# Performance work log

Hardware: AMD Instinct MI355X
Metric: run time of the kernel (lower is better)

## Reference

```python
"""Hybrid streaming-encoder trunk: DEPTH layers of a Griffin-style parallel-branch mixer
(chunked relative-bias attention + chunked gMLP spatial gating) followed by a SwiGLU FFN,
with pre-RMSNorm, plain residual adds and a final RMSNorm.

Inputs : x (BATCH, SEQ, D_MODEL) float32 plus per-layer parameters stacked on a leading DEPTH axis.
Output : (BATCH, SEQ, D_MODEL).
"""
import jax, jax.numpy as jnp
from jax import lax
import numpy as np

D_MODEL = 1024
BATCH = 4
SEQ = 4096
DEPTH = 2

CHUNK = 64
LEFT_CHUNKS = 8
BAND = (LEFT_CHUNKS + 1) * CHUNK
ATT_HEADS = 8
ATT_HEAD_DIM = 64
ATT_WIDTH = ATT_HEADS * ATT_HEAD_DIM
MAX_REL_DIST = 128
SGU_CHUNK = 128
SGU_GROUPS = 4
SGU_WIDTH = 512
SGU_GROUP_DIM = SGU_WIDTH // SGU_GROUPS
N_BRANCHES = 2
IN_WIDTH = 3 * ATT_WIDTH + 2 * SGU_WIDTH + N_BRANCHES * D_MODEL
D_FF = -(-(8 * D_MODEL) // (3 * 256)) * 256
EPS = 1e-6


def rmsnorm(x, g):
    xf = x.astype(jnp.float32)
    xf = xf * lax.rsqrt(jnp.mean(xf * xf, axis=-1, keepdims=True) + EPS)
    return (xf * g.astype(jnp.float32)).astype(x.dtype)


def layernorm(x, g, b):
    xf = x.astype(jnp.float32)
    mu = jnp.mean(xf, axis=-1, keepdims=True)
    var = jnp.mean(jnp.square(xf - mu), axis=-1, keepdims=True)
    y = (xf - mu) * lax.rsqrt(var + EPS) * g.astype(jnp.float32) + b.astype(jnp.float32)
    return y.astype(x.dtype)


def chunked_rel_attention(q, k, v, rel_bias):
    """q,k,v: (B, S, H, Dh); rel_bias: (H, 2*MAX_REL_DIST+1). Each chunk attends to its own
    chunk and the LEFT_CHUNKS previous chunks via a gathered key band. Returns (B, S, H*Dh)."""
    B, S, H, Dh = q.shape
    nc = S // CHUNK
    pad = LEFT_CHUNKS * CHUNK
    qc = q.reshape(B, nc, CHUNK, H, Dh)
    kp = jnp.pad(k, ((0, 0), (pad, 0), (0, 0), (0, 0)))
    vp = jnp.pad(v, ((0, 0), (pad, 0), (0, 0), (0, 0)))
    band_idx = jnp.arange(nc)[:, None] * CHUNK + jnp.arange(BAND)[None, :]
    kb = kp[:, band_idx]
    vb = vp[:, band_idx]
    scores = jnp.einsum('bcqhd,bckhd->bhcqk', qc, kb).astype(jnp.float32) * (Dh ** -0.5)
    q_pos = pad + jnp.arange(CHUNK)
    k_pos = jnp.arange(BAND)
    rel = jnp.clip(q_pos[:, None] - k_pos[None, :], -MAX_REL_DIST, MAX_REL_DIST) + MAX_REL_DIST
    bias = rel_bias.astype(jnp.float32)[:, rel]
    scores = scores + bias[None, :, None, :, :]
    key_chunk = jnp.arange(nc)[:, None] - LEFT_CHUNKS + (k_pos // CHUNK)[None, :]
    valid = key_chunk >= 0
    scores = jnp.where(valid[None, None, :, None, :], scores, jnp.float32(-1e30))
    probs = jax.nn.softmax(scores, axis=-1).astype(v.dtype)
    out = jnp.einsum('bhcqk,bckhd->bcqhd', probs, vb)
    return out.reshape(B, S, H * Dh)


def spatial_gating(u, v, ln_g, ln_b, w_s, b_s):
    """gMLP spatial gating over chunks of SGU_CHUNK positions: u * (W_s LN(v) + b), with W_s a
    lower-triangular (diagonal included) position-mixing matrix per channel group.
    u, v: (B, S, SGU_WIDTH); w_s: (G, T, T) [to, from]; b_s: (G, T)."""
    B, S, _ = v.shape
    ng = S // SGU_CHUNK
    v = layernorm(v, ln_g, ln_b)
    vg = v.reshape(B, ng, SGU_CHUNK, SGU_GROUPS, SGU_GROUP_DIM)
    causal = jnp.tril(jnp.ones((SGU_CHUNK, SGU_CHUNK), dtype=bool))
    w = jnp.where(causal[None], w_s, jnp.zeros_like(w_s))
    mixed = jnp.einsum('gts,bnsgd->bntgd', w, vg) + b_s.T[None, None, :, :, None]
    return u * mixed.reshape(B, S, SGU_WIDTH)


def setup_inputs(seed: int = 0) -> dict:
    key = jax.random.key(seed)
    ks = jax.random.split(key, 16)
    f32 = jnp.float32

    def nrm(k, shape, scale):
        return jax.random.normal(k, shape, f32) * scale

    x = nrm(ks[0], (BATCH, SEQ, D_MODEL), 1.0)
    norm_mix = 1.0 + nrm(ks[1], (DEPTH, D_MODEL), 0.02)
    w_in = nrm(ks[2], (DEPTH, D_MODEL, IN_WIDTH), D_MODEL ** -0.5)
    att_rel_bias = nrm(ks[3], (DEPTH, ATT_HEADS, 2 * MAX_REL_DIST + 1), 0.1)
    sgu_norm_gain = 1.0 + nrm(ks[4], (DEPTH, SGU_WIDTH), 0.02)
    sgu_norm_bias = nrm(ks[5], (DEPTH, SGU_WIDTH), 0.02)
    sgu_w = nrm(ks[6], (DEPTH, SGU_GROUPS, SGU_CHUNK, SGU_CHUNK), 0.5 * SGU_CHUNK ** -0.5)
    sgu_b = 1.0 + nrm(ks[7], (DEPTH, SGU_GROUPS, SGU_CHUNK), 0.02)
    w_br_att = nrm(ks[8], (DEPTH, ATT_WIDTH, D_MODEL), ATT_WIDTH ** -0.5)
    w_br_sgu = nrm(ks[9], (DEPTH, SGU_WIDTH, D_MODEL), SGU_WIDTH ** -0.5)
    b_gate = nrm(ks[10], (DEPTH, N_BRANCHES, D_MODEL), 0.02)
    w_out = nrm(ks[11], (DEPTH, D_MODEL, D_MODEL), D_MODEL ** -0.5)
    norm_ffn = 1.0 + nrm(ks[12], (DEPTH, D_MODEL), 0.02)
    w_ffn_in = nrm(ks[13], (DEPTH, D_MODEL, 2 * D_FF), D_MODEL ** -0.5)
    w_ffn_out = nrm(ks[14], (DEPTH, D_FF, D_MODEL), D_FF ** -0.5)
    norm_final = 1.0 + nrm(ks[15], (D_MODEL,), 0.02)
    return {"x": x, "norm_mix": norm_mix, "w_in": w_in, "att_rel_bias": att_rel_bias,
            "sgu_norm_gain": sgu_norm_gain, "sgu_norm_bias": sgu_norm_bias,
            "sgu_w": sgu_w, "sgu_b": sgu_b, "w_br_att": w_br_att, "w_br_sgu": w_br_sgu,
            "b_gate": b_gate, "w_out": w_out, "norm_ffn": norm_ffn,
            "w_ffn_in": w_ffn_in, "w_ffn_out": w_ffn_out, "norm_final": norm_final}


def reference(x, norm_mix, w_in, att_rel_bias, sgu_norm_gain, sgu_norm_bias, sgu_w, sgu_b,
              w_br_att, w_br_sgu, b_gate, w_out, norm_ffn, w_ffn_in, w_ffn_out, norm_final):
    B, S, D = x.shape
    h = x
    for l in range(DEPTH):
        xn = rmsnorm(h, norm_mix[l])
        proj = xn @ w_in[l]
        q, k, v, u, vs, gate_logits = jnp.split(
            proj, np.cumsum([ATT_WIDTH, ATT_WIDTH, ATT_WIDTH, SGU_WIDTH, SGU_WIDTH]).tolist(), axis=-1)
        q = q.reshape(B, S, ATT_HEADS, ATT_HEAD_DIM)
        k = k.reshape(B, S, ATT_HEADS, ATT_HEAD_DIM)
        v = v.reshape(B, S, ATT_HEADS, ATT_HEAD_DIM)
        att = chunked_rel_attention(q, k, v, att_rel_bias[l])
        sgu = spatial_gating(jax.nn.gelu(u), jax.nn.gelu(vs), sgu_norm_gain[l], sgu_norm_bias[l],
                             sgu_w[l], sgu_b[l])
        br_att = att @ w_br_att[l]
        br_sgu = sgu @ w_br_sgu[l]
        gates = jax.nn.sigmoid(gate_logits.reshape(B, S, N_BRANCHES, D) + b_gate[l])
        merged = gates[:, :, 0] * br_att + gates[:, :, 1] * br_sgu
        h = h + merged @ w_out[l]
        hn = rmsnorm(h, norm_ffn[l])
        g, up = jnp.split(hn @ w_ffn_in[l], 2, axis=-1)
        h = h + (jax.nn.silu(g) * up) @ w_ffn_out[l]
    return rmsnorm(h, norm_final)
```

## Files before the change

### kernel.hip

```cpp
#include <hip/hip_runtime.h>
#include <cstdio>
#include <cstdint>

#ifndef MK_LAUNCHES
#define MK_LAUNCHES 1
#endif

#define LAS __attribute__((address_space(3)))
#define GAS __attribute__((address_space(1)))
typedef unsigned short bf16_t;
typedef short bf16x8 __attribute__((ext_vector_type(8)));
typedef short s16x4 __attribute__((ext_vector_type(4)));
typedef float f32x2 __attribute__((ext_vector_type(2)));
typedef float f32x4 __attribute__((ext_vector_type(4)));
typedef float f32x16 __attribute__((ext_vector_type(16)));
typedef unsigned u32x2 __attribute__((ext_vector_type(2)));
typedef unsigned u32x4 __attribute__((ext_vector_type(4)));
typedef __bf16 bf16x2_t __attribute__((ext_vector_type(2)));
typedef _Float16 f16x2_t __attribute__((ext_vector_type(2)));

constexpr int M = 16384, D = 1024, SEQ = 4096, NBATCH = 4, DEPTH = 2;
constexpr int AW = 512, SW = 512, INW = 4608, DFF = 2816, NH = 8;
constexpr float EPS = 1e-6f;
constexpr float LOG2E = 1.4426950408889634f;
constexpr float QSCALE = 0.125f * LOG2E;
constexpr int NWAVES = 8, NTHREADS = 512;

constexpr size_t MiB = 1u << 20;
constexpr size_t WS_CTL = 0, CTL_ZERO_BYTES = 64 * 1024;
constexpr size_t WS_STATS = 1 * MiB;
constexpr size_t WS_SGWB = 1 * MiB + 512 * 1024;
constexpr size_t WS_R2 = 1 * MiB + 768 * 1024;
constexpr size_t WS_W = 2 * MiB, W_LAYER = 30 * MiB;
constexpr size_t W_IN = 0, W_BR = 9 * MiB, W_OUT = 11 * MiB, W_FI = 13 * MiB, W_FO = 24 * MiB;
constexpr size_t WS_XN = 64 * MiB;
constexpr size_t WS_Q = 96 * MiB, WS_K = 112 * MiB, WS_VT = 128 * MiB, WS_UG = 144 * MiB, WS_VGT = 160 * MiB, WS_G0 = 176 * MiB, WS_G1 = 208 * MiB;
constexpr size_t WS_MG = 96 * MiB;
constexpr size_t WS_ACT = 96 * MiB;
constexpr size_t WS_END = 240 * MiB;
constexpr int CW_BAR = 1024;

__device__ __forceinline__ unsigned pk_bf16(float lo, float hi) { f32x2 v = {lo, hi}; bf16x2_t b = __builtin_convertvector(v, bf16x2_t); return __builtin_bit_cast(unsigned, b); }
__device__ __forceinline__ unsigned pk_f16(float lo, float hi) { f32x2 v = {lo, hi}; f16x2_t b = __builtin_convertvector(v, f16x2_t); return __builtin_bit_cast(unsigned, b); }
__device__ __forceinline__ float bf_lo(unsigned w) { return __uint_as_float(w << 16); }
__device__ __forceinline__ float bf_hi(unsigned w) { return __uint_as_float(w & 0xffff0000u); }
__device__ __forceinline__ float h_lo(unsigned w) { f16x2_t h = __builtin_bit_cast(f16x2_t, w); return (float)h[0]; }
__device__ __forceinline__ float h_hi(unsigned w) { f16x2_t h = __builtin_bit_cast(f16x2_t, w); return (float)h[1]; }
__device__ __forceinline__ float fexp2(float x) { return __builtin_amdgcn_exp2f(x); }
__device__ __forceinline__ float frcp(float x) { return __builtin_amdgcn_rcpf(x); }
__device__ __forceinline__ float sigmoidf_(float z) { return frcp(1.f + fexp2(-LOG2E * z)); }
__device__ __forceinline__ float gelu_tanh(float x) { const float t = x * (1.f + 0.044715f * x * x) * (-2.302208198f); return x * frcp(1.f + fexp2(t)); }
__device__ __forceinline__ float wave_sum(float v) {
#pragma unroll
    for (int o = 1; o < 64; o <<= 1) v += __shfl_xor(v, o);
    return v;
}
__device__ __forceinline__ int crow(int r, int hi) { return (r & 3) + 8 * (r >> 2) + 4 * hi; }

namespace pg8 {
constexpr int BM = 256, BK = 64, HALF = 128, HTB = HALF * BK * 2, STAGE_BYTES = 8 * HTB;
__host__ __device__ __forceinline__ int lds_byte(int r, int c) { const int st = (r >> 4) * 2 + (c >> 5), rr = r & 15, cc = c & 31, ob = rr * 64 + cc * 2; return st * 1024 + (ob ^ (((ob >> 9) & 1) << 5)); }
__host__ __device__ __forceinline__ void stage_rc(int b, int& R, int& C) { const int st = b / 1024, sb = b % 1024, swz = sb ^ (((sb >> 9) & 1) << 5); R = (st >> 1) * 16 + swz / 64; C = (st & 1) * 32 + (swz % 64) / 2; }
__host__ __device__ __forceinline__ int perm32(int rho) { const int n = rho >> 4, i = rho & 15; return 8 * (i >> 2) + 4 * n + (i & 3); }

struct Unit { const char* A; const char* B; int kind, r0, c0; };

template <class Epi, class Sched>
__device__ __forceinline__ void gemm_phase(LAS unsigned char* lds, const int K, const Sched& S, const Epi& E) {
    int tid = threadIdx.x; asm volatile("" : "+v"(tid));
    const int wid = __builtin_amdgcn_readfirstlane(tid >> 6), lane = tid & 63, wr = wid >> 2, wc = wid & 3, fr = lane & 15, fq = lane >> 4;
    const int nt = K / BK;
    unsigned voffA[2], voffB[2];
#pragma unroll
    for (int i = 0; i < 2; ++i) { int R, C; stage_rc(tid * 16 + i * 8192, R, C); const int Rb = (R & ~31) + perm32(R & 31);
        voffA[i] = (unsigned)(R * K + C) * 2u; voffB[i] = (unsigned)(Rb * K + C) * 2u; }
    const size_t kstep = (size_t)(BK * 2);
    const size_t hstep = (size_t)HALF * K * 2;
    const unsigned ldsw = (unsigned)wid * 1024u;
    const int aoff = lds_byte(wr * 64 + fr, fq * 8), boff = lds_byte(wc * 32 + fr, fq * 8);
#define PG8_SA(b, h) (((b) * 2 + (h)) * HTB)
#define PG8_SB(b, h) ((4 + (b) * 2 + (h)) * HTB)
#define PG8_STAGE(bufoff, gbase, voff) do { _Pragma("unroll") for (int _i = 0; _i < 2; ++_i) \
        __builtin_amdgcn_global_load_lds((const unsigned*)((const char*)(gbase) + (voff)[_i]), (LAS unsigned*)(lds + (bufoff) + ldsw + _i * 8192), 16, 0, 0); } while (0)
#define PG8_LDA(dst, b, h) do { _Pragma("unroll") for (int m = 0; m < 4; ++m) _Pragma("unroll") for (int k = 0; k < 2; ++k) dst[m][k] = *(const LAS bf16x8*)(lds + PG8_SA(b, h) + aoff + m * 2048 + k * 1024); } while (0)
#define PG8_LDB(dst, b, h) do { _Pragma("unroll") for (int n = 0; n < 2; ++n) _Pragma("unroll") for (int k = 0; k < 2; ++k) dst[n][k] = *(const LAS bf16x8*)(lds + PG8_SB(b, h) + boff + n * 2048 + k * 1024); } while (0)
#define PG8_MMA(ai, bj, At, Bt) do { __builtin_amdgcn_s_setprio(1); _Pragma("unroll") for (int m = 0; m < 4; ++m) _Pragma("unroll") for (int n = 0; n < 2; ++n) _Pragma("unroll") for (int k = 0; k < 2; ++k) \
        acc[ai][bj][m][n] = __builtin_amdgcn_mfma_f32_16x16x32_bf16(Bt[n][k], At[m][k], acc[ai][bj][m][n], 0, 0, 0); __builtin_amdgcn_s_setprio(0); } while (0)
#define PG8_WAIT_V(n) asm volatile("s_waitcnt vmcnt(" #n ")" ::: "memory")
#define PG8_WAIT_L(n) asm volatile("s_waitcnt lgkmcnt(" #n ")" ::: "memory")
#define PG8_BAR __builtin_amdgcn_s_barrier()
#define PG8_SCHED __builtin_amdgcn_sched_barrier(0)
    Unit cur, nxt; int ui = 0;
    if (!S.next(0, cur)) return;
    f32x4 acc[2][2][4][2];
#pragma unroll
    for (int a = 0; a < 2; ++a)
#pragma unroll
        for (int b = 0; b < 2; ++b)
#pragma unroll
            for (int m = 0; m < 4; ++m)
#pragma unroll
                for (int n = 0; n < 2; ++n) acc[a][b][m][n] = (f32x4){0.f, 0.f, 0.f, 0.f};
    bf16x8 At[4][2], B0[2][2], B1[2][2];
    const char* cA = cur.A; const char* cB = cur.B;
    PG8_STAGE(PG8_SB(0, 0), cB, voffB); PG8_STAGE(PG8_SB(0, 1), cB + hstep, voffB); PG8_STAGE(PG8_SA(0, 0), cA, voffA); PG8_STAGE(PG8_SA(0, 1), cA + hstep, voffA);
    if (wr == 1) PG8_BAR;
    PG8_WAIT_V(2); PG8_BAR;
    PG8_STAGE(PG8_SB(1, 0), cB + kstep, voffB); PG8_STAGE(PG8_SA(1, 0), cA + kstep, voffA); PG8_STAGE(PG8_SB(1, 1), cB + hstep + kstep, voffB);
    PG8_WAIT_V(6); PG8_BAR;
    for (;;) {
        const bool has_next = S.next(ui + 1, nxt);
        const char* nA = has_next ? nxt.A : cA; const char* nB = has_next ? nxt.B : cB;
        for (int t = 0; t < nt; t += 2) {
            if (Epi::MID_T > 0 && t == Epi::MID_T) E.mid(acc, cur, wr, wc, fr, fq);
            const bool last = (t == nt - 2);
            const char* a1 = cA + (size_t)(t + 1) * kstep;
            const char* a2 = last ? nA : cA + (size_t)(t + 2) * kstep; const char* b2 = last ? nB : cB + (size_t)(t + 2) * kstep;
            const char* a3 = a2 + kstep; const char* b3 = b2 + kstep;
            PG8_LDB(B0, 0, 0); PG8_LDB(B1, 0, 1); PG8_SCHED; PG8_LDA(At, 0, 0); PG8_STAGE(PG8_SA(1, 1), a1 + hstep, voffA);
            PG8_WAIT_V(8); PG8_WAIT_L(0); PG8_BAR; PG8_MMA(0, 0, At, B0); PG8_MMA(0, 1, At, B1); PG8_BAR; PG8_SCHED;
            PG8_LDA(At, 0, 1); PG8_STAGE(PG8_SB(0, 0), b2, voffB); PG8_STAGE(PG8_SB(0, 1), b2 + hstep, voffB); PG8_STAGE(PG8_SA(0, 0), a2, voffA);
            PG8_WAIT_V(8); PG8_WAIT_L(0); PG8_BAR; PG8_MMA(1, 0, At, B0); PG8_MMA(1, 1, At, B1); PG8_BAR; PG8_SCHED;
            PG8_LDB(B0, 1, 0); PG8_LDB(B1, 1, 1); PG8_SCHED; PG8_LDA(At, 1, 0); PG8_STAGE(PG8_SA(0, 1), a2 + hstep, voffA);
            PG8_WAIT_V(8); PG8_WAIT_L(0); PG8_BAR; PG8_MMA(0, 0, At, B0); PG8_MMA(0, 1, At, B1); PG8_BAR; PG8_SCHED;
            PG8_LDA(At, 1, 1); PG8_STAGE(PG8_SB(1, 0), b3, voffB); PG8_STAGE(PG8_SB(1, 1), b3 + hstep, voffB); PG8_STAGE(PG8_SA(1, 0), a3, voffA);
            PG8_WAIT_V(8); PG8_WAIT_L(0); PG8_BAR; PG8_MMA(1, 0, At, B0); PG8_MMA(1, 1, At, B1); PG8_BAR; PG8_SCHED;
        }
        if (wr == 0) PG8_BAR;
        E(acc, cur, wr, wc, fr, fq);
        if (!has_next) break;
#pragma unroll
        for (int a = 0; a < 2; ++a)
#pragma unroll
            for (int b = 0; b < 2; ++b)
#pragma unroll
                for (int m = 0; m < 4; ++m)
#pragma unroll
                    for (int n = 0; n < 2; ++n) acc[a][b][m][n] = (f32x4){0.f, 0.f, 0.f, 0.f};
        cur = nxt; cA = nA; cB = nB; ++ui;
        if (wr == 1) PG8_BAR;
    }
    PG8_WAIT_V(0);
    PG8_BAR;
#undef PG8_SA
#undef PG8_SB
#undef PG8_STAGE
#undef PG8_LDA
#undef PG8_LDB
#undef PG8_MMA
#undef PG8_WAIT_V
#undef PG8_WAIT_L
#undef PG8_BAR
#undef PG8_SCHED
}
}
using pg8::Unit;

enum { K_Q = 0, K_K = 1, K_U = 2, K_G0 = 3, K_G1 = 4, K_VT = 5, K_VGT = 6 };

struct Epi1 {
    static constexpr int MID_T = 0;
    bf16_t *Q, *Kb, *VT, *UG, *VGT; unsigned short *G0, *G1; const float* bgate; f32x2* stats;
    __device__ __forceinline__ void mid(f32x4 (&)[2][2][4][2], const Unit&, int, int, int, int) const {}
    __device__ __forceinline__ void operator()(const f32x4 (&acc)[2][2][4][2], const Unit& u, int wr, int wc, int fr, int fq) const {
        const int kind = u.kind;
        const int rowb = u.r0 + wr * 64 + fr, colb = u.c0 + wc * 32 + 8 * fq;
        if (kind == K_Q || kind == K_K || kind == K_U) {
            bf16_t* O = kind == K_Q ? Q : (kind == K_K ? Kb : UG);
            const float sc = kind == K_Q ? QSCALE : 1.f;
#pragma unroll
            for (int ai = 0; ai < 2; ++ai)
#pragma unroll
                for (int m = 0; m < 4; ++m) { bf16_t* rowp = O + (size_t)(rowb + ai * 128 + m * 16) * 512 + colb;
#pragma unroll
                    for (int bj = 0; bj < 2; ++bj) { f32x4 v0 = acc[ai][bj][m][0], v1 = acc[ai][bj][m][1];
                        if (kind == K_U) {
#pragma unroll
                            for (int e = 0; e < 4; ++e) { v0[e] = gelu_tanh(v0[e]); v1[e] = gelu_tanh(v1[e]); } }
                        else { v0 = v0 * sc; v1 = v1 * sc; }
                        u32x4 w; w.x = pk_bf16(v0[0], v0[1]); w.y = pk_bf16(v0[2], v0[3]); w.z = pk_bf16(v1[0], v1[1]); w.w = pk_bf16(v1[2], v1[3]);
                        *(u32x4*)(rowp + bj * 128) = w; } }
        } else if (kind == K_G0 || kind == K_G1) {
            unsigned short* O = kind == K_G0 ? G0 : G1; const float* bg = bgate + (kind == K_G0 ? 0 : D);
            f32x4 bv[2][2];
#pragma unroll
            for (int bj = 0; bj < 2; ++bj) { bv[bj][0] = *(const f32x4*)(bg + colb + bj * 128); bv[bj][1] = *(const f32x4*)(bg + colb + bj * 128 + 4); }
#pragma unroll
            for (int ai = 0; ai < 2; ++ai)
#pragma unroll
                for (int m = 0; m < 4; ++m) { unsigned short* rowp = O + (size_t)(rowb + ai * 128 + m * 16) * 1024 + colb;
#pragma unroll
                    for (int bj = 0; bj < 2; ++bj) { f32x4 v0 = acc[ai][bj][m][0] + bv[bj][0], v1 = acc[ai][bj][m][1] + bv[bj][1];
#pragma unroll
                        for (int e = 0; e < 4; ++e) { v0[e] = sigmoidf_(v0[e]); v1[e] = sigmoidf_(v1[e]); }
                        u32x4 w; w.x = pk_f16(v0[0], v0[1]); w.y = pk_f16(v0[2], v0[3]); w.z = pk_f16(v1[0], v1[1]); w.w = pk_f16(v1[2], v1[3]);
                        *(u32x4*)(rowp + bj * 128) = w; } }
        } else if (kind == K_VT) {
            const int cb = u.c0 + wc * 32 + 16 * (fq >> 1) + 4 * (fq & 1);
#pragma unroll
            for (int ai = 0; ai < 2; ++ai)
#pragma unroll
                for (int m = 0; m < 4; ++m) { bf16_t* rowp = VT + (size_t)(rowb + ai * 128 + m * 16) * M + cb;
#pragma unroll
                    for (int bj = 0; bj < 2; ++bj) { const f32x4 v0 = acc[ai][bj][m][0], v1 = acc[ai][bj][m][1];
                        u32x2 w0, w1; w0.x = pk_bf16(v0[0], v0[1]); w0.y = pk_bf16(v0[2], v0[3]); w1.x = pk_bf16(v1[0], v1[1]); w1.y = pk_bf16(v1[2], v1[3]);
                        *(u32x2*)(rowp + bj * 128) = w0; *(u32x2*)(rowp + bj * 128 + 8) = w1; } }
        } else {
            const int slot = (u.r0 >> 8) * 2 + wr;
#pragma unroll
            for (int bj = 0; bj < 2; ++bj) {
                f32x4 s0 = (f32x4){0.f, 0.f, 0.f, 0.f}, s1 = s0, q0 = s0, q1 = s0;
#pragma unroll
                for (int ai = 0; ai < 2; ++ai)
#pragma unroll
                    for (int m = 0; m < 4; ++m) { f32x4 v0 = acc[ai][bj][m][0], v1 = acc[ai][bj][m][1];
#pragma unroll
                        for (int e = 0; e < 4; ++e) { v0[e] = gelu_tanh(v0[e]); v1[e] = gelu_tanh(v1[e]); }
                        s0 += v0; s1 += v1; q0 += v0 * v0; q1 += v1 * v1;
                        u32x4 w; w.x = pk_bf16(v0[0], v0[1]); w.y = pk_bf16(v0[2], v0[3]); w.z = pk_bf16(v1[0], v1[1]); w.w = pk_bf16(v1[2], v1[3]);
                        *(u32x4*)(VGT + (size_t)(rowb + ai * 128 + m * 16) * M + colb + bj * 128) = w; }
#pragma unroll
                for (int e = 0; e < 4; ++e) { float a = s0[e], b = q0[e], c = s1[e], d = q1[e];
#pragma unroll
                    for (int o = 1; o < 16; o <<= 1) { a += __shfl_xor(a, o); b += __shfl_xor(b, o); c += __shfl_xor(c, o); d += __shfl_xor(d, o); }
                    if (fr == 0) { stats[(size_t)(colb + bj * 128 + e) * 4 + slot] = (f32x2){a, b}; stats[(size_t)(colb + bj * 128 + 4 + e) * 4 + slot] = (f32x2){c, d}; } }
                asm volatile("" ::: "memory");
            }
        }
    }
};

struct Epi2 {
    static constexpr int MID_T = 8;
    const unsigned short *G0, *G1; bf16_t* MG;
    __device__ __forceinline__ void mid(f32x4 (&acc)[2][2][4][2], const Unit& u, int wr, int wc, int fr, int fq) const {
        int rowb = u.r0 + wr * 64 + fr, colb = u.c0 + wc * 32 + 8 * fq;
        asm volatile("" : "+v"(rowb), "+v"(colb));
#pragma unroll
        for (int ai = 0; ai < 2; ++ai)
#pragma unroll
            for (int m = 0; m < 4; ++m) { const size_t off = (size_t)(rowb + ai * 128 + m * 16) * 1024 + colb;
#pragma unroll
                for (int bj = 0; bj < 2; ++bj) { const u32x4 a = *(const u32x4*)(G0 + off + bj * 128), b = *(const u32x4*)(G1 + off + bj * 128);
                    f32x4 r0, r1;
                    r0[0] = h_lo(a.x) * frcp(h_lo(b.x)); r0[1] = h_hi(a.x) * frcp(h_hi(b.x)); r0[2] = h_lo(a.y) * frcp(h_lo(b.y)); r0[3] = h_hi(a.y) * frcp(h_hi(b.y));
                    r1[0] = h_lo(a.z) * frcp(h_lo(b.z)); r1[1] = h_hi(a.z) * frcp(h_hi(b.z)); r1[2] = h_lo(a.w) * frcp(h_lo(b.w)); r1[3] = h_hi(a.w) * frcp(h_hi(b.w));
                    acc[ai][bj][m][0] *= r0; acc[ai][bj][m][1] *= r1; }
                asm volatile("" ::: "memory"); }
    }
    __device__ __forceinline__ void operator()(const f32x4 (&acc)[2][2][4][2], const Unit& u, int wr, int wc, int fr, int fq) const {
        const int rowb = u.r0 + wr * 64 + fr, colb = u.c0 + wc * 32 + 8 * fq;
#pragma unroll
        for (int ai = 0; ai < 2; ++ai)
#pragma unroll
            for (int m = 0; m < 4; ++m) { const size_t off = (size_t)(rowb + ai * 128 + m * 16) * 1024 + colb;
#pragma unroll
                for (int bj = 0; bj < 2; ++bj) { const u32x4 b = *(const u32x4*)(G1 + off + bj * 128);
                    const f32x4 v0 = acc[ai][bj][m][0], v1 = acc[ai][bj][m][1];
                    u32x4 w; w.x = pk_bf16(v0[0] * h_lo(b.x), v0[1] * h_hi(b.x)); w.y = pk_bf16(v0[2] * h_lo(b.y), v0[3] * h_hi(b.y));
                    w.z = pk_bf16(v1[0] * h_lo(b.z), v1[1] * h_hi(b.z)); w.w = pk_bf16(v1[2] * h_lo(b.w), v1[3] * h_hi(b.w));
                    *(u32x4*)(MG + off + bj * 128) = w; }
                asm volatile("" ::: "memory"); }
    }
};

struct Epi3 {
    static constexpr int MID_T = 0;
    const float* base; float* out;
    __device__ __forceinline__ void mid(f32x4 (&)[2][2][4][2], const Unit&, int, int, int, int) const {}
    __device__ __forceinline__ void operator()(const f32x4 (&acc)[2][2][4][2], const Unit& u, int wr, int wc, int fr, int fq) const {
        const int rowb = u.r0 + wr * 64 + fr, colb = u.c0 + wc * 32 + 8 * fq;
#pragma unroll
        for (int ai = 0; ai < 2; ++ai)
#pragma unroll
            for (int m = 0; m < 4; ++m) { const size_t off = (size_t)(rowb + ai * 128 + m * 16) * D + colb;
#pragma unroll
                for (int bj = 0; bj < 2; ++bj) { const f32x4 b0 = *(const f32x4*)(base + off + bj * 128), b1 = *(const f32x4*)(base + off + bj * 128 + 4);
                    *(f32x4*)(out + off + bj * 128) = b0 + acc[ai][bj][m][0]; *(f32x4*)(out + off + bj * 128 + 4) = b1 + acc[ai][bj][m][1]; }
                asm volatile("" ::: "memory"); }
    }
};

struct Epi4 {
    static constexpr int MID_T = 0;
    bf16_t* ACT;
    __device__ __forceinline__ void mid(f32x4 (&)[2][2][4][2], const Unit&, int, int, int, int) const {}
    __device__ __forceinline__ void operator()(const f32x4 (&acc)[2][2][4][2], const Unit& u, int wr, int wc, int fr, int fq) const {
        const int rowb = u.r0 + wr * 64 + fr, colb = u.c0 + wc * 32 + 8 * fq;
#pragma unroll
        for (int ai = 0; ai < 2; ++ai)
#pragma unroll
            for (int m = 0; m < 4; ++m) { const f32x4 g0 = acc[ai][0][m][0], g1 = acc[ai][0][m][1], u0 = acc[ai][1][m][0], u1 = acc[ai][1][m][1]; f32x4 v0, v1;
#pragma unroll
                for (int e = 0; e < 4; ++e) { v0[e] = g0[e] * sigmoidf_(g0[e]) * u0[e]; v1[e] = g1[e] * sigmoidf_(g1[e]) * u1[e]; }
                u32x4 w; w.x = pk_bf16(v0[0], v0[1]); w.y = pk_bf16(v0[2], v0[3]); w.z = pk_bf16(v1[0], v1[1]); w.w = pk_bf16(v1[2], v1[3]);
                *(u32x4*)(ACT + (size_t)(rowb + ai * 128 + m * 16) * DFF + colb) = w; }
    }
};

struct Sched1 {
    const bf16_t* XN; const bf16_t* WT; int G, c;
    __device__ __forceinline__ bool next(int i, Unit& u) const {
        const int L = i * G + c; if (L >= 1152) return false;
        const int x = L & 7, off = L >> 3;
        if (off < 112) { const int pm = 8 * x + (off & 7), t = off >> 3;
            const int wt = t < 4 ? t : (t < 6 ? t + 2 : t + 4);
            u.A = (const char*)(XN + (size_t)pm * 256 * D); u.B = (const char*)(WT + (size_t)wt * 256 * D); u.r0 = pm * 256;
            if (t < 2) { u.kind = K_Q; u.c0 = t * 256; } else if (t < 4) { u.kind = K_K; u.c0 = (t - 2) * 256; } else if (t < 6) { u.kind = K_U; u.c0 = (t - 4) * 256; }
            else if (t < 10) { u.kind = K_G0; u.c0 = (t - 6) * 256; } else { u.kind = K_G1; u.c0 = (t - 10) * 256; }
        } else { const int o2 = off - 112, pn = 8 * x + (o2 & 7), w = o2 >> 3;
            const int wt = w < 2 ? 4 + w : 6 + w;
            u.A = (const char*)(WT + (size_t)wt * 256 * D); u.B = (const char*)(XN + (size_t)pn * 256 * D);
            u.kind = w < 2 ? K_VT : K_VGT; u.r0 = (w & 1) * 256; u.c0 = pn * 256; }
        return true;
    }
};
struct SchedN {
    const bf16_t* A; const bf16_t* Bt; int K, nN, cw, G, c;
    __device__ __forceinline__ bool next(int i, Unit& u) const {
        const int L = i * G + c; if (L >= 64 * nN) return false;
        const int x = L & 7, off = L >> 3, pm = 8 * x + (off & 7), pn = off >> 3;
        u.A = (const char*)(A + (size_t)pm * 256 * K); u.B = (const char*)(Bt + (size_t)pn * 256 * K); u.kind = 0; u.r0 = pm * 256; u.c0 = pn * cw; return true;
    }
};

#define XB_TMO      128
#define XB_XCNT(j)  (256  + 64 * (j))
#define XB_XSUB(j)  (1280 + 64 * (j))
#define XB_XGEN(j)  (2304 + 64 * (j))
#define XB_TOP      3328
#define XB_TOPGEN   3392
#define XCD_BAR_WORDS 3456
#define XB_SPIN_CAP (1u << 18)
__device__ __forceinline__ unsigned xb_ld(unsigned* p)              { return __hip_atomic_load(p, __ATOMIC_RELAXED, __HIP_MEMORY_SCOPE_AGENT); }
__device__ __forceinline__ unsigned xb_add(unsigned* p, unsigned v) { return __hip_atomic_fetch_add(p, v, __ATOMIC_RELAXED, __HIP_MEMORY_SCOPE_AGENT); }
__device__ __forceinline__ unsigned xb_xcc_id() { return (unsigned)__builtin_amdgcn_s_getreg((3 << 11) | 20) & 0xFu; }
#define XB_SPIN(cond, bar) do { unsigned _sp = 0; while (cond) { __builtin_amdgcn_s_sleep(1); \
    if ((++_sp & 255u) == 0u) { if (xb_ld(&(bar)[XB_TMO])) break; if (_sp > XB_SPIN_CAP) { atomicAdd(&(bar)[XB_TMO], 1u); break; } } } } while (0)
struct XcdBarrier { unsigned* bar; unsigned x; volatile LAS unsigned* st; };
__device__ __forceinline__ XcdBarrier xcd_barrier_post(unsigned* bar, volatile LAS unsigned* st) {
    XcdBarrier b; b.bar = bar; b.x = xb_xcc_id(); b.st = st;
    if (threadIdx.x == 0) (void)xb_add(&bar[XB_XCNT(b.x)], 1u);
    return b;
}
__device__ __forceinline__ void xcd_barrier_complete(unsigned* bar, unsigned x, unsigned& nloc, unsigned& nx) {
    const unsigned G = gridDim.x * gridDim.y * gridDim.z;
    unsigned sum, cnt, mine, sp = 0u;
    for (;;) {
        sum = 0u; cnt = 0u; mine = 0u;
#pragma unroll
        for (unsigned j = 0; j < 16; ++j) { const unsigned c = xb_ld(&bar[XB_XCNT(j)]); sum += c; cnt += (c > 0u) ? 1u : 0u; mine = (j == x) ? c : mine; }
        if (sum == G) break;
        __builtin_amdgcn_s_sleep(1);
        if ((++sp & 255u) == 0u) { if (xb_ld(&bar[XB_TMO])) break; if (sp > XB_SPIN_CAP) { atomicAdd(&bar[XB_TMO], 1u); break; } }
    }
    nloc = mine > 0u ? mine : 1u; nx = cnt > 0u ? cnt : 1u;
}
__device__ __forceinline__ void xcd_barrier(const XcdBarrier& b) {
    asm volatile("s_waitcnt vmcnt(0)" ::: "memory");
    __syncthreads();
    if (threadIdx.x == 0) {
        unsigned* bar = b.bar;
        __builtin_amdgcn_s_waitcnt(0);
        unsigned nloc = b.st[0], nx = b.st[1];
        if (nloc == 0u) { xcd_barrier_complete(bar, b.x, nloc, nx); b.st[0] = nloc; b.st[1] = nx; }
        const unsigned old = xb_add(&bar[XB_XSUB(b.x)], 1u);
        const unsigned gen = old / nloc;
        if (old + 1u == (gen + 1u) * nloc) {
            __builtin_amdgcn_fence(__ATOMIC_RELEASE, "agent");
            asm volatile("s_waitcnt vmcnt(0)" ::: "memory");
            const unsigned og = xb_add(&bar[XB_TOP], 1u);
            const unsigned tg = og / nx;
            if (og + 1u == (tg + 1u) * nx) xb_add(&bar[XB_TOPGEN], 1u);
            else XB_SPIN(xb_ld(&bar[XB_TOPGEN]) == tg, bar);
            __builtin_amdgcn_fence(__ATOMIC_ACQUIRE, "agent");
            xb_add(&bar[XB_XGEN(b.x)], 1u);
            asm volatile("s_waitcnt vmcnt(0)" ::: "memory");
        } else {
            XB_SPIN(xb_ld(&bar[XB_XGEN(b.x)]) == gen, bar);
            __builtin_amdgcn_fence(__ATOMIC_ACQUIRE, "agent");
            asm volatile("s_waitcnt vmcnt(0)" ::: "memory");
        }
    }
    __syncthreads();
}

struct Args { const float* in[16]; float* out; unsigned char* ws; int ph_lo, ph_hi; };

__device__ __forceinline__ void transpose_item(const float* W, int N, bf16_t* WT, int ldk, int koff, int k0, int n0, int drow0, LAS float* scr, int lane) {
#pragma unroll 8
    for (int i = 0; i < 32; ++i) { const int kk = 2 * i + (lane >> 5); scr[kk * 33 + (lane & 31)] = W[(size_t)(k0 + kk) * N + n0 + (lane & 31)]; }
    asm volatile("s_waitcnt lgkmcnt(0)" ::: "memory");
    const int c = lane & 7;
#pragma unroll
    for (int j = 0; j < 4; ++j) { const int n = (lane >> 3) + 8 * j; const LAS float* s = scr + (8 * c) * 33 + n;
        u32x4 o; o.x = pk_bf16(s[0 * 33], s[1 * 33]); o.y = pk_bf16(s[2 * 33], s[3 * 33]); o.z = pk_bf16(s[4 * 33], s[5 * 33]); o.w = pk_bf16(s[6 * 33], s[7 * 33]);
        *(u32x4*)(WT + (size_t)(drow0 + n) * ldk + koff + k0 + 8 * c) = o; }
    asm volatile("s_waitcnt lgkmcnt(0)" ::: "memory");
}
__device__ __forceinline__ void rms_row_bf16(const float* xrow, const float* g, bf16_t* orow, int lane) {
    const f32x4* xr = (const f32x4*)xrow + lane; const f32x4* gr = (const f32x4*)g + lane;
    f32x4 v[4]; float s = 0.f;
#pragma unroll
    for (int j = 0; j < 4; ++j) { v[j] = xr[64 * j]; s += (v[j].x * v[j].x + v[j].y * v[j].y) + (v[j].z * v[j].z + v[j].w * v[j].w); }
    const float r = 1.0f / sqrtf(wave_sum(s) * (1.f / D) + EPS);
    u32x2* o8 = (u32x2*)orow + lane;
#pragma unroll
    for (int j = 0; j < 4; ++j) { const f32x4 q = gr[64 * j]; u32x2 w; w.x = pk_bf16(v[j].x * r * q.x, v[j].y * r * q.y); w.y = pk_bf16(v[j].z * r * q.z, v[j].w * r * q.w); o8[64 * j] = w; }
}
__device__ __forceinline__ void rms_row_f32(const float* xrow, const float* g, float* orow, int lane) {
    const f32x4* xr = (const f32x4*)xrow + lane; const f32x4* gr = (const f32x4*)g + lane;
    f32x4 v[4]; float s = 0.f;
#pragma unroll
    for (int j = 0; j < 4; ++j) { v[j] = xr[64 * j]; s += (v[j].x * v[j].x + v[j].y * v[j].y) + (v[j].z * v[j].z + v[j].w * v[j].w); }
    const float r = 1.0f / sqrtf(wave_sum(s) * (1.f / D) + EPS);
    f32x4* o = (f32x4*)orow + lane;
#pragma unroll
    for (int j = 0; j < 4; ++j) { const f32x4 q = gr[64 * j]; o[64 * j] = v[j] * r * q; }
}

__device__ __forceinline__ void attn_unit(int b, int c, const bf16_t* Q, const bf16_t* Kb, const bf16_t* VT, bf16_t* AS, const float* relb, LAS float* tab, LAS unsigned char* qlds, int wid, int lane) {
    const int r32 = lane & 31, hi = lane >> 5;
    for (int i = lane; i < 257; i += 64) tab[i] = relb[wid * 257 + i] * LOG2E;
    const float c256 = relb[wid * 257 + 256] * LOG2E;
    const int t0 = b * SEQ + 64 * c;
#pragma unroll
    for (int qb = 0; qb < 2; ++qb)
#pragma unroll
        for (int d0 = 0; d0 < 4; ++d0) *(LAS bf16x8*)(qlds + (qb * 4 + d0) * 1024 + lane * 16) = *(const bf16x8*)(Q + (size_t)(t0 + 32 * qb + r32) * 512 + 64 * wid + 16 * d0 + 8 * hi);
    f32x16 o[2][2];
#pragma unroll
    for (int db = 0; db < 2; ++db)
#pragma unroll
        for (int qb = 0; qb < 2; ++qb)
#pragma unroll
            for (int r = 0; r < 16; ++r) o[db][qb][r] = 0.f;
    float mrun[2] = {-1e30f, -1e30f}, lrun[2] = {0.f, 0.f};
    const int kt0 = c >= 8 ? 0 : 8 - c;
    for (int kt = kt0; kt < 9; ++kt) {
        const int kbase = t0 - 512 + 64 * kt;
        bf16x8 kf[2][4];
#pragma unroll
        for (int kh = 0; kh < 2; ++kh)
#pragma unroll
            for (int d0 = 0; d0 < 4; ++d0) kf[kh][d0] = *(const bf16x8*)(Kb + (size_t)(kbase + 32 * kh + r32) * 512 + 64 * wid + 16 * d0 + 8 * hi);
        u32x4 pk[2][2][2];
        LAS unsigned char* qp = qlds + lane * 16; asm volatile("" : "+v"(qp));
#pragma unroll
        for (int qb = 0; qb < 2; ++qb) {
            f32x16 p0, p1;
            if (kt < 6) {
#pragma unroll
                for (int r = 0; r < 16; ++r) { p0[r] = c256; p1[r] = c256; }
            } else {
                const int base = 640 + 32 * qb + r32 - 64 * kt - 4 * hi;
#pragma unroll
                for (int r = 0; r < 16; ++r) { const int i0 = base - ((r & 3) + 8 * (r >> 2)); p0[r] = tab[i0 > 256 ? 256 : i0]; const int i1 = i0 - 32; p1[r] = tab[i1 > 256 ? 256 : i1]; }
            }
#pragma unroll
            for (int d0 = 0; d0 < 4; ++d0) { const bf16x8 qfr = *(const LAS bf16x8*)(qp + (qb * 4 + d0) * 1024);
                p0 = __builtin_amdgcn_mfma_f32_32x32x16_bf16(kf[0][d0], qfr, p0, 0, 0, 0); p1 = __builtin_amdgcn_mfma_f32_32x32x16_bf16(kf[1][d0], qfr, p1, 0, 0, 0); }
            float mx = fmaxf(p0[0], p1[0]);
#pragma unroll
            for (int r = 1; r < 16; ++r) mx = fmaxf(mx, fmaxf(p0[r], p1[r]));
            mx = fmaxf(mx, __shfl_xor(mx, 32));
            const float mnew = fmaxf(mrun[qb], mx), alpha = fexp2(mrun[qb] - mnew); mrun[qb] = mnew;
            float rs = 0.f;
#pragma unroll
            for (int r = 0; r < 16; ++r) { p0[r] = fexp2(p0[r] - mnew); p1[r] = fexp2(p1[r] - mnew); rs += p0[r] + p1[r]; }
            lrun[qb] = lrun[qb] * alpha + rs;
#pragma unroll
            for (int r = 0; r < 16; ++r) { o[0][qb][r] *= alpha; o[1][qb][r] *= alpha; }
#pragma unroll
            for (int s = 0; s < 2; ++s) {
                pk[qb][0][s] = (u32x4){pk_bf16(p0[8 * s], p0[8 * s + 1]), pk_bf16(p0[8 * s + 2], p0[8 * s + 3]), pk_bf16(p0[8 * s + 4], p0[8 * s + 5]), pk_bf16(p0[8 * s + 6], p0[8 * s + 7])};
                pk[qb][1][s] = (u32x4){pk_bf16(p1[8 * s], p1[8 * s + 1]), pk_bf16(p1[8 * s + 2], p1[8 * s + 3]), pk_bf16(p1[8 * s + 4], p1[8 * s + 5]), pk_bf16(p1[8 * s + 6], p1[8 * s + 7])};
            }
        }
#pragma unroll
        for (int db = 0; db < 2; ++db) {
            bf16x8 vf[2][2];
#pragma unroll
            for (int kh = 0; kh < 2; ++kh)
#pragma unroll
                for (int s = 0; s < 2; ++s) vf[kh][s] = *(const bf16x8*)(VT + (size_t)(64 * wid + 32 * db + r32) * M + kbase + 32 * kh + 16 * s + 8 * hi);
#pragma unroll
            for (int qb = 0; qb < 2; ++qb)
#pragma unroll
                for (int kh = 0; kh < 2; ++kh)
#pragma unroll
                    for (int s = 0; s < 2; ++s) o[db][qb] = __builtin_amdgcn_mfma_f32_32x32x16_bf16(vf[kh][s], __builtin_bit_cast(bf16x8, pk[qb][kh][s]), o[db][qb], 0, 0, 0);
        }
    }
#pragma unroll
    for (int qb = 0; qb < 2; ++qb) {
        const float l = lrun[qb] + __shfl_xor(lrun[qb], 32), inv = 1.0f / l;
        bf16_t* orow = AS + (size_t)(t0 + 32 * qb + r32) * D + 64 * wid + 4 * hi;
#pragma unroll
        for (int db = 0; db < 2; ++db)
#pragma unroll
            for (int g4 = 0; g4 < 4; ++g4) { u32x2 w; w.x = pk_bf16(o[db][qb][4 * g4] * inv, o[db][qb][4 * g4 + 1] * inv); w.y = pk_bf16(o[db][qb][4 * g4 + 2] * inv, o[db][qb][4 * g4 + 3] * inv);
                *(u32x2*)(orow + 32 * db + 8 * g4) = w; }
    }
}

__device__ __forceinline__ void sgu_unit(int n, int g, const bf16_t* VGT, const bf16_t* UG, const f32x2* stats, const bf16_t* SGWb, const float* R2, const float* bs, const float* lng, const float* lnb,
                                         bf16_t* AS, LAS f32x2* st, int tid, int wid, int lane) {
    const int r32 = lane & 31, hi = lane >> 5, tok0 = 128 * n;
    __syncthreads();
    if (tid < 128) { const f32x2* sp = stats + (size_t)(tok0 + tid) * 4; const f32x2 a = sp[0], b = sp[1], c = sp[2], d = sp[3];
        const float S = (a.x + b.x) + (c.x + d.x), Q2 = (a.y + b.y) + (c.y + d.y), mu = S * (1.f / SW), var = fmaxf(Q2 * (1.f / SW) - mu * mu, 0.f);
        st[tid] = (f32x2){mu, 1.0f / sqrtf(var + EPS)}; }
    __syncthreads();
    const int cb = wid >> 1;
    const bf16_t* vrow = VGT + (size_t)(128 * g + 32 * cb + r32) * M + tok0 + 8 * hi;
    for (int tbi = 0; tbi < 2; ++tbi) {
        const int tb = 2 * (wid & 1) + tbi;
        f32x16 acc;
#pragma unroll
        for (int r = 0; r < 16; ++r) acc[r] = 0.f;
        const bf16_t* wrow = SGWb + (size_t)(g * 128 + 32 * tb + r32) * 128 + 8 * hi;
        const int nsteps = 2 * (tb + 1);
        for (int s = 0; s < nsteps; ++s) {
            const u32x4 raw = *(const u32x4*)(vrow + 16 * s);
            const LAS f32x4* sp = (const LAS f32x4*)(st + 16 * s + 8 * hi);
            const f32x4 m01 = sp[0], m23 = sp[1], m45 = sp[2], m67 = sp[3];
            u32x4 a;
            a.x = pk_bf16((bf_lo(raw.x) - m01[0]) * m01[1], (bf_hi(raw.x) - m01[2]) * m01[3]);
            a.y = pk_bf16((bf_lo(raw.y) - m23[0]) * m23[1], (bf_hi(raw.y) - m23[2]) * m23[3]);
            a.z = pk_bf16((bf_lo(raw.z) - m45[0]) * m45[1], (bf_hi(raw.z) - m45[2]) * m45[3]);
            a.w = pk_bf16((bf_lo(raw.w) - m67[0]) * m67[1], (bf_hi(raw.w) - m67[2]) * m67[3]);
            const bf16x8 wf = *(const bf16x8*)(wrow + 16 * s);
            acc = __builtin_amdgcn_mfma_f32_32x32x16_bf16(__builtin_bit_cast(bf16x8, a), wf, acc, 0, 0, 0);
        }
        const int t = 32 * tb + r32;
        const float r2t = R2[g * 128 + t], bst = bs[g * 128 + t];
        const size_t tok = (size_t)(tok0 + t);
#pragma unroll
        for (int q4 = 0; q4 < 4; ++q4) { const int ch = 128 * g + 32 * cb + 8 * q4 + 4 * hi;
            const f32x4 lg = *(const f32x4*)(lng + ch), lb = *(const f32x4*)(lnb + ch);
            const u32x2 ug = *(const u32x2*)(UG + tok * 512 + ch);
            const float v0 = bf_lo(ug.x) * (lg[0] * acc[4 * q4] + lb[0] * r2t + bst), v1 = bf_hi(ug.x) * (lg[1] * acc[4 * q4 + 1] + lb[1] * r2t + bst);
            const float v2 = bf_lo(ug.y) * (lg[2] * acc[4 * q4 + 2] + lb[2] * r2t + bst), v3 = bf_hi(ug.y) * (lg[3] * acc[4 * q4 + 3] + lb[3] * r2t + bst);
            u32x2 w; w.x = pk_bf16(v0, v1); w.y = pk_bf16(v2, v3);
            *(u32x2*)(AS + tok * D + 512 + ch) = w; }
    }
}

constexpr int LDS_BYTES = 147456;
constexpr int MISC_OFF = 131072 + 320;

__global__ void __launch_bounds__(NTHREADS, 2) mega_fwd(Args args) {
    extern __shared__ __attribute__((aligned(16))) unsigned char lds_raw[];
    LAS unsigned char* lds = (LAS unsigned char*)lds_raw;
    volatile LAS unsigned* MISC = (volatile LAS unsigned*)(lds + MISC_OFF);
    const int tid = threadIdx.x, lane = tid & 63, wid = __builtin_amdgcn_readfirstlane(tid >> 6);
    const int G = gridDim.x, bx = blockIdx.x;
    const int vcu = (G % 8 == 0) ? (bx % 8) * (G / 8) + bx / 8 : bx;
    unsigned char* ws = args.ws;
    unsigned* ctl = (unsigned*)(ws + WS_CTL);
    for (int u = tid; u < (LDS_BYTES - 131072) / 4; u += NTHREADS) ((LAS unsigned*)(lds + 131072))[u] = 0u;
    __syncthreads();
    XcdBarrier bar; bar.bar = ctl + CW_BAR; bar.x = 0; bar.st = nullptr;
    if (MK_LAUNCHES == 1) bar = xcd_barrier_post(ctl + CW_BAR, MISC + 8);
    const int lo = args.ph_lo, hi_ = args.ph_hi;
#ifndef PH_MASK
#define PH_MASK 0x1ff
#endif
#define IN(k) (lo <= (k) && (k) < hi_)
#define PHON(j) ((PH_MASK >> (j)) & 1)
#define SEAM(k) do { if (MK_LAUNCHES == 1 && IN((k) + 1)) xcd_barrier(bar); } while (0)

    const float* x = args.in[0]; float* H = args.out;
#define P_XN   ((bf16_t*)(ws + WS_XN))
#define P_Q    ((bf16_t*)(ws + WS_Q))
#define P_K    ((bf16_t*)(ws + WS_K))
#define P_VT   ((bf16_t*)(ws + WS_VT))
#define P_UG   ((bf16_t*)(ws + WS_UG))
#define P_VGT  ((bf16_t*)(ws + WS_VGT))
#define P_G0   ((unsigned short*)(ws + WS_G0))
#define P_G1   ((unsigned short*)(ws + WS_G1))
#define P_MG   ((bf16_t*)(ws + WS_MG))
#define P_ACT  ((bf16_t*)(ws + WS_ACT))
#define P_STATS ((f32x2*)(ws + WS_STATS))
#define P_SGWB ((bf16_t*)(ws + WS_SGWB))
#define P_R2   ((float*)(ws + WS_R2))
    const int gw = vcu * NWAVES + wid, NGW = G * NWAVES;

    if (PHON(0) && IN(0)) {
        LAS float* scr = (LAS float*)(lds + wid * 16384);
        constexpr int I_IN = 16 * 144, I_BA = 8 * 32, I_BS = 8 * 32, I_OUT = 16 * 32, I_FI = 16 * 176, I_FO = 44 * 32, I_LAYER = I_IN + I_BA + I_BS + I_OUT + I_FI + I_FO;
        for (int it = gw; it < DEPTH * I_LAYER; it += NGW) {
            const int l = it / I_LAYER; int r = it % I_LAYER;
            unsigned char* wl = ws + WS_W + (size_t)l * W_LAYER;
            if (r < I_IN) { const int kb = r / 144, nb = r % 144; transpose_item(args.in[2] + (size_t)l * D * INW, INW, (bf16_t*)(wl + W_IN), D, 0, 64 * kb, 32 * nb, 32 * nb, scr, lane); continue; } r -= I_IN;
            if (r < I_BA) { const int kb = r / 32, nb = r % 32; transpose_item(args.in[8] + (size_t)l * AW * D, D, (bf16_t*)(wl + W_BR), D, 0, 64 * kb, 32 * nb, 32 * nb, scr, lane); continue; } r -= I_BA;
            if (r < I_BS) { const int kb = r / 32, nb = r % 32; transpose_item(args.in[9] + (size_t)l * SW * D, D, (bf16_t*)(wl + W_BR), D, 512, 64 * kb, 32 * nb, 32 * nb, scr, lane); continue; } r -= I_BS;
            if (r < I_OUT) { const int kb = r / 32, nb = r % 32; transpose_item(args.in[11] + (size_t)l * D * D, D, (bf16_t*)(wl + W_OUT), D, 0, 64 * kb, 32 * nb, 32 * nb, scr, lane); continue; } r -= I_OUT;
            if (r < I_FI) { const int kb = r / 176, nb = r % 176, n0 = 32 * nb;
                const int nn = n0 < DFF ? n0 : n0 - DFF, drow = 256 * (nn / 128) + (nn % 128) + (n0 < DFF ? 0 : 128);
                transpose_item(args.in[13] + (size_t)l * D * 2 * DFF, 2 * DFF, (bf16_t*)(wl + W_FI), D, 0, 64 * kb, n0, drow, scr, lane); continue; } r -= I_FI;
            { const int kb = r / 32, nb = r % 32; transpose_item(args.in[14] + (size_t)l * DFF * D, D, (bf16_t*)(wl + W_FO), DFF, 0, 64 * kb, 32 * nb, 32 * nb, scr, lane); }
        }
        for (int row = gw; row < DEPTH * 4 * 128; row += NGW) { const int t = row & 127; const float* wr_ = args.in[6] + (size_t)row * 128;
            const float a = (lane <= t) ? wr_[lane] : 0.f, b = (lane + 64 <= t) ? wr_[lane + 64] : 0.f;
            P_SGWB[(size_t)row * 128 + lane] = (bf16_t)(pk_bf16(a, 0.f) & 0xffffu); P_SGWB[(size_t)row * 128 + lane + 64] = (bf16_t)(pk_bf16(b, 0.f) & 0xffffu);
            const float s = wave_sum(a + b); if (lane == 0) P_R2[row] = s; }
        for (int m = gw; m < M; m += NGW) rms_row_bf16(x + (size_t)m * D, args.in[1], P_XN + (size_t)m * D, lane);
        SEAM(0);
    }
    for (int l = 0; l < DEPTH; ++l) {
        const int pb = 1 + 8 * l;
        unsigned char* wl = ws + WS_W + (size_t)l * W_LAYER;
        if (PHON(1) && IN(pb + 0)) {
            Sched1 S{P_XN, (const bf16_t*)(wl + W_IN), G, bx};
            Epi1 E{P_Q, P_K, P_VT, P_UG, P_VGT, P_G0, P_G1, args.in[10] + (size_t)l * 2 * D, P_STATS};
            pg8::gemm_phase<Epi1, Sched1>(lds, D, S, E);
            SEAM(pb + 0);
        }
        if (PHON(2) && IN(pb + 1)) {
            int tid = threadIdx.x; asm volatile("" : "+v"(tid));
            const int lane = tid & 63, wid = __builtin_amdgcn_readfirstlane(tid >> 6);
            for (int uu = vcu; uu < 256; uu += G) attn_unit(uu >> 6, uu & 63, P_Q, P_K, P_VT, P_XN, args.in[3] + (size_t)l * NH * 257, (LAS float*)(lds + wid * 2048), lds + 65536 + wid * 8192, wid, lane);
            for (int uu = vcu; uu < 512; uu += G) sgu_unit(uu >> 2, uu & 3, P_VGT, P_UG, P_STATS, P_SGWB + (size_t)l * 4 * 128 * 128, P_R2 + l * 512, args.in[7] + l * 512, args.in[4] + l * SW, args.in[5] + l * SW,
                                                           P_XN, (LAS f32x2*)(lds + 32768), tid, wid, lane);
            SEAM(pb + 1);
        }
        if (PHON(3) && IN(pb + 2)) {
            SchedN S{P_XN, (const bf16_t*)(wl + W_BR), D, 4, 256, G, bx};
            Epi2 E{P_G0, P_G1, P_MG};
            pg8::gemm_phase<Epi2, SchedN>(lds, D, S, E);
            SEAM(pb + 2);
        }
        if (PHON(4) && IN(pb + 3)) {
            SchedN S{P_MG, (const bf16_t*)(wl + W_OUT), D, 4, 256, G, bx};
            Epi3 E{l == 0 ? x : (const float*)H, H};
            pg8::gemm_phase<Epi3, SchedN>(lds, D, S, E);
            SEAM(pb + 3);
        }
        if (PHON(5) && IN(pb + 4)) {
            int lane = threadIdx.x & 63; asm volatile("" : "+v"(lane));
            for (int m = gw; m < M; m += NGW) rms_row_bf16(H + (size_t)m * D, args.in[12] + l * D, P_XN + (size_t)m * D, lane);
            SEAM(pb + 4);
        }
        if (PHON(6) && IN(pb + 5)) {
            SchedN S{P_XN, (const bf16_t*)(wl + W_FI), D, 22, 128, G, bx};
            Epi4 E{P_ACT};
            pg8::gemm_phase<Epi4, SchedN>(lds, D, S, E);
            SEAM(pb + 5);
        }
        if (PHON(7) && IN(pb + 6)) {
            SchedN S{P_ACT, (const bf16_t*)(wl + W_FO), DFF, 4, 256, G, bx};
            Epi3 E{H, H};
            pg8::gemm_phase<Epi3, SchedN>(lds, DFF, S, E);
            SEAM(pb + 6);
        }
        if (PHON(8) && IN(pb + 7)) {
            int lane = threadIdx.x & 63; asm volatile("" : "+v"(lane));
            if (l + 1 < DEPTH) { for (int m = gw; m < M; m += NGW) rms_row_bf16(H + (size_t)m * D, args.in[1] + (l + 1) * D, P_XN + (size_t)m * D, lane); SEAM(pb + 7); }
            else { for (int m = gw; m < M; m += NGW) rms_row_f32(H + (size_t)m * D, args.in[15], H + (size_t)m * D, lane); }
        }
    }
#undef IN
#undef SEAM
}

extern "C" void kernel_launch(void* const* d_in, const int* in_sizes, int n_in, void* d_out, int out_size, void* d_ws, size_t ws_size, hipStream_t stream) {
    static int grid = 0;
    if (grid == 0) {
        if (n_in != 16 || out_size != M * D || ws_size < WS_END) { fprintf(stderr, "kernel_launch: unexpected shapes (n_in %d, out %d, ws %zu)\n", n_in, out_size, ws_size); grid = -1; return; }
        int dev = 0, cus = 0, per_cu = 0;
        if (hipGetDevice(&dev) != hipSuccess || hipDeviceGetAttribute(&cus, hipDeviceAttributeMultiprocessorCount, dev) != hipSuccess) { grid = -1; return; }
        if (hipFuncSetAttribute((const void*)mega_fwd, hipFuncAttributeMaxDynamicSharedMemorySize, LDS_BYTES) != hipSuccess) { fprintf(stderr, "kernel_launch: hipFuncSetAttribute failed\n"); grid = -1; return; }
        if (hipOccupancyMaxActiveBlocksPerMultiprocessor(&per_cu, (const void*)mega_fwd, NTHREADS, LDS_BYTES) != hipSuccess || per_cu < 1) { fprintf(stderr, "kernel_launch: occupancy query says %d blocks per CU\n", per_cu); (void)hipGetLastError(); grid = -1; return; }
        grid = cus;
    }
    if (grid < 0) return;
    (void)hipMemsetAsync((char*)d_ws + WS_CTL, 0, CTL_ZERO_BYTES, stream);
    Args a{};
    for (int i = 0; i < 16; ++i) a.in[i] = (const float*)d_in[i];
    a.out = (float*)d_out; a.ws = (unsigned char*)d_ws;
    constexpr int NPH = 1 + 8 * DEPTH;
    if (MK_LAUNCHES == 1) { a.ph_lo = 0; a.ph_hi = NPH; hipLaunchKernelGGL(mega_fwd, dim3(grid), dim3(NTHREADS), LDS_BYTES, stream, a); }
    else for (int p = 0; p < NPH; ++p) { a.ph_lo = p; a.ph_hi = p + 1; hipLaunchKernelGGL(mega_fwd, dim3(grid), dim3(NTHREADS), LDS_BYTES, stream, a); }
}
```

Before: 1.341 ms.

## Store Q/K/V/VG in MFMA-fragment tiled layouts and restructure attention/SGU units

The QKV and SGU projection epilogues now write Q, K, V^T and VG^T in fragment-tiled layouts, and UG uses a padded row stride. This lets attention and SGU load MFMA operands with contiguous per-lane vector reads. Attention prefetches the next K tile, vectorizes the relative-bias table lookup, and uses a lazy max-rescale threshold instead of rescaling on every tile. SGU becomes per-wave tasks. Probe macros for repeating phases are added but default off. The trade-off is more workspace and more complex index math in the epilogues.

Result: faster. 1.307 ms (-2.5%).

```diff
diff --git a/kernel.hip b/kernel.hip
--- a/kernel.hip
+++ b/kernel.hip
@@ -4,6 +4,16 @@
 
 #ifndef MK_LAUNCHES
 #define MK_LAUNCHES 1
+#endif
+
+#ifndef PROBE_REP
+#define PROBE_REP (-1)
+#endif
+#ifndef PROBE_SUB
+#define PROBE_SUB 0
+#endif
+#ifndef PROBE_BARS
+#define PROBE_BARS 0
 #endif
 
 #define LAS __attribute__((address_space(3)))
@@ -25,6 +35,7 @@
 constexpr float LOG2E = 1.4426950408889634f;
 constexpr float QSCALE = 0.125f * LOG2E;
 constexpr int NWAVES = 8, NTHREADS = 512;
+constexpr int KP = 576;
 
 constexpr size_t MiB = 1u << 20;
 constexpr size_t WS_CTL = 0, CTL_ZERO_BYTES = 64 * 1024;
@@ -34,10 +45,10 @@
 constexpr size_t WS_W = 2 * MiB, W_LAYER = 30 * MiB;
 constexpr size_t W_IN = 0, W_BR = 9 * MiB, W_OUT = 11 * MiB, W_FI = 13 * MiB, W_FO = 24 * MiB;
 constexpr size_t WS_XN = 64 * MiB;
-constexpr size_t WS_Q = 96 * MiB, WS_K = 112 * MiB, WS_VT = 128 * MiB, WS_UG = 144 * MiB, WS_VGT = 160 * MiB, WS_G0 = 176 * MiB, WS_G1 = 208 * MiB;
+constexpr size_t WS_Q = 96 * MiB, WS_K = 112 * MiB, WS_VT = 128 * MiB, WS_UG = 144 * MiB, WS_VGT = 162 * MiB, WS_G0 = 184 * MiB, WS_G1 = 216 * MiB;
 constexpr size_t WS_MG = 96 * MiB;
 constexpr size_t WS_ACT = 96 * MiB;
-constexpr size_t WS_END = 240 * MiB;
+constexpr size_t WS_END = 248 * MiB;
 constexpr int CW_BAR = 1024;
 
 __device__ __forceinline__ unsigned pk_bf16(float lo, float hi) { f32x2 v = {lo, hi}; bf16x2_t b = __builtin_convertvector(v, bf16x2_t); return __builtin_bit_cast(unsigned, b); }
@@ -160,72 +171,76 @@
 
 struct Epi1 {
     static constexpr int MID_T = 0;
-    bf16_t *Q, *Kb, *VT, *UG, *VGT; unsigned short *G0, *G1; const float* bgate; f32x2* stats;
+    unsigned char* ws; const float* bgate;
     __device__ __forceinline__ void mid(f32x4 (&)[2][2][4][2], const Unit&, int, int, int, int) const {}
     __device__ __forceinline__ void operator()(const f32x4 (&acc)[2][2][4][2], const Unit& u, int wr, int wc, int fr, int fq) const {
         const int kind = u.kind;
-        const int rowb = u.r0 + wr * 64 + fr, colb = u.c0 + wc * 32 + 8 * fq;
+        int rowb = u.r0 + wr * 64 + fr, colb = u.c0 + wc * 32 + 8 * fq;
+        asm volatile("" : "+v"(rowb), "+v"(colb));
         if (kind == K_Q || kind == K_K || kind == K_U) {
-            bf16_t* O = kind == K_Q ? Q : (kind == K_K ? Kb : UG);
+            bf16_t* O = (bf16_t*)(ws + (kind == K_Q ? WS_Q : (kind == K_K ? WS_K : WS_UG)));
             const float sc = kind == K_Q ? QSCALE : 1.f;
 #pragma unroll
             for (int ai = 0; ai < 2; ++ai)
 #pragma unroll
-                for (int m = 0; m < 4; ++m) { bf16_t* rowp = O + (size_t)(rowb + ai * 128 + m * 16) * 512 + colb;
-#pragma unroll
-                    for (int bj = 0; bj < 2; ++bj) { f32x4 v0 = acc[ai][bj][m][0], v1 = acc[ai][bj][m][1];
+                for (int m = 0; m < 4; ++m) { const int tok = rowb + ai * 128 + m * 16;
+#pragma unroll
+                    for (int bj = 0; bj < 2; ++bj) { f32x4 v0 = acc[ai][bj][m][0], v1 = acc[ai][bj][m][1]; const int col = colb + bj * 128;
+                        bf16_t* dst = kind == K_U ? O + (unsigned)(tok * KP + col) : O + (unsigned)((((tok >> 5) * 8 + (col >> 6)) * 4 + ((col >> 4) & 3)) * 512 + ((col >> 3) & 1) * 256 + (tok & 31) * 8);
                         if (kind == K_U) {
 #pragma unroll
                             for (int e = 0; e < 4; ++e) { v0[e] = gelu_tanh(v0[e]); v1[e] = gelu_tanh(v1[e]); } }
                         else { v0 = v0 * sc; v1 = v1 * sc; }
                         u32x4 w; w.x = pk_bf16(v0[0], v0[1]); w.y = pk_bf16(v0[2], v0[3]); w.z = pk_bf16(v1[0], v1[1]); w.w = pk_bf16(v1[2], v1[3]);
-                        *(u32x4*)(rowp + bj * 128) = w; } }
+                        *(u32x4*)dst = w; } }
         } else if (kind == K_G0 || kind == K_G1) {
-            unsigned short* O = kind == K_G0 ? G0 : G1; const float* bg = bgate + (kind == K_G0 ? 0 : D);
-            f32x4 bv[2][2];
-#pragma unroll
-            for (int bj = 0; bj < 2; ++bj) { bv[bj][0] = *(const f32x4*)(bg + colb + bj * 128); bv[bj][1] = *(const f32x4*)(bg + colb + bj * 128 + 4); }
-#pragma unroll
-            for (int ai = 0; ai < 2; ++ai)
-#pragma unroll
-                for (int m = 0; m < 4; ++m) { unsigned short* rowp = O + (size_t)(rowb + ai * 128 + m * 16) * 1024 + colb;
-#pragma unroll
-                    for (int bj = 0; bj < 2; ++bj) { f32x4 v0 = acc[ai][bj][m][0] + bv[bj][0], v1 = acc[ai][bj][m][1] + bv[bj][1];
+            unsigned short* O = (unsigned short*)(ws + (kind == K_G0 ? WS_G0 : WS_G1)); const float* bg = bgate + (kind == K_G0 ? 0 : D);
+#pragma unroll
+            for (int bj = 0; bj < 2; ++bj) { const f32x4 bv0 = *(const f32x4*)(bg + colb + bj * 128), bv1 = *(const f32x4*)(bg + colb + bj * 128 + 4);
+#pragma unroll
+                for (int ai = 0; ai < 2; ++ai)
+#pragma unroll
+                    for (int m = 0; m < 4; ++m) { f32x4 v0 = acc[ai][bj][m][0] + bv0, v1 = acc[ai][bj][m][1] + bv1;
 #pragma unroll
                         for (int e = 0; e < 4; ++e) { v0[e] = sigmoidf_(v0[e]); v1[e] = sigmoidf_(v1[e]); }
                         u32x4 w; w.x = pk_f16(v0[0], v0[1]); w.y = pk_f16(v0[2], v0[3]); w.z = pk_f16(v1[0], v1[1]); w.w = pk_f16(v1[2], v1[3]);
-                        *(u32x4*)(rowp + bj * 128) = w; } }
+                        *(u32x4*)(O + (unsigned)((rowb + ai * 128 + m * 16) * 1024 + colb + bj * 128)) = w; } }
         } else if (kind == K_VT) {
-            const int cb = u.c0 + wc * 32 + 16 * (fq >> 1) + 4 * (fq & 1);
+            bf16_t* VT = (bf16_t*)(ws + WS_VT);
 #pragma unroll
             for (int ai = 0; ai < 2; ++ai)
 #pragma unroll
-                for (int m = 0; m < 4; ++m) { bf16_t* rowp = VT + (size_t)(rowb + ai * 128 + m * 16) * M + cb;
-#pragma unroll
-                    for (int bj = 0; bj < 2; ++bj) { const f32x4 v0 = acc[ai][bj][m][0], v1 = acc[ai][bj][m][1];
+                for (int m = 0; m < 4; ++m) { const int ch = rowb + ai * 128 + m * 16, hd = ch >> 6, dd = ch & 63;
+#pragma unroll
+                    for (int bj = 0; bj < 2; ++bj) { const f32x4 v0 = acc[ai][bj][m][0], v1 = acc[ai][bj][m][1]; const int t8 = colb + bj * 128;
+                        const unsigned f = (unsigned)(((((t8 >> 6) * 8 + hd) * 2 + (dd >> 5)) * 2 + ((t8 >> 5) & 1)) * 2 + ((t8 >> 4) & 1));
+                        bf16_t* dst = VT + f * 512 + (dd & 31) * 8 + 4 * ((t8 >> 3) & 1);
                         u32x2 w0, w1; w0.x = pk_bf16(v0[0], v0[1]); w0.y = pk_bf16(v0[2], v0[3]); w1.x = pk_bf16(v1[0], v1[1]); w1.y = pk_bf16(v1[2], v1[3]);
-                        *(u32x2*)(rowp + bj * 128) = w0; *(u32x2*)(rowp + bj * 128 + 8) = w1; } }
+                        *(u32x2*)dst = w0; *(u32x2*)(dst + 256) = w1; } }
         } else {
+            bf16_t* VGT = (bf16_t*)(ws + WS_VGT); f32x2* stats = (f32x2*)(ws + WS_STATS);
             const int slot = (u.r0 >> 8) * 2 + wr;
 #pragma unroll
-            for (int bj = 0; bj < 2; ++bj) {
-                f32x4 s0 = (f32x4){0.f, 0.f, 0.f, 0.f}, s1 = s0, q0 = s0, q1 = s0;
-#pragma unroll
-                for (int ai = 0; ai < 2; ++ai)
-#pragma unroll
-                    for (int m = 0; m < 4; ++m) { f32x4 v0 = acc[ai][bj][m][0], v1 = acc[ai][bj][m][1];
-#pragma unroll
-                        for (int e = 0; e < 4; ++e) { v0[e] = gelu_tanh(v0[e]); v1[e] = gelu_tanh(v1[e]); }
-                        s0 += v0; s1 += v1; q0 += v0 * v0; q1 += v1 * v1;
-                        u32x4 w; w.x = pk_bf16(v0[0], v0[1]); w.y = pk_bf16(v0[2], v0[3]); w.z = pk_bf16(v1[0], v1[1]); w.w = pk_bf16(v1[2], v1[3]);
-                        *(u32x4*)(VGT + (size_t)(rowb + ai * 128 + m * 16) * M + colb + bj * 128) = w; }
-#pragma unroll
-                for (int e = 0; e < 4; ++e) { float a = s0[e], b = q0[e], c = s1[e], d = q1[e];
-#pragma unroll
-                    for (int o = 1; o < 16; o <<= 1) { a += __shfl_xor(a, o); b += __shfl_xor(b, o); c += __shfl_xor(c, o); d += __shfl_xor(d, o); }
-                    if (fr == 0) { stats[(size_t)(colb + bj * 128 + e) * 4 + slot] = (f32x2){a, b}; stats[(size_t)(colb + bj * 128 + 4 + e) * 4 + slot] = (f32x2){c, d}; } }
-                asm volatile("" ::: "memory");
-            }
+            for (int bj = 0; bj < 2; ++bj)
+#pragma unroll
+                for (int n = 0; n < 2; ++n) {
+                    f32x4 s0 = (f32x4){0.f, 0.f, 0.f, 0.f}, q0 = s0; const int t4 = colb + bj * 128 + 4 * n;
+#pragma unroll
+                    for (int ai = 0; ai < 2; ++ai)
+#pragma unroll
+                        for (int m = 0; m < 4; ++m) { f32x4 v0 = acc[ai][bj][m][n]; const int ch = rowb + ai * 128 + m * 16;
+#pragma unroll
+                            for (int e = 0; e < 4; ++e) v0[e] = gelu_tanh(v0[e]);
+                            s0 += v0; q0 += v0 * v0;
+                            u32x2 w; w.x = pk_bf16(v0[0], v0[1]); w.y = pk_bf16(v0[2], v0[3]);
+                            *(u32x2*)(VGT + (unsigned)(((t4 >> 4) * 16 + (ch >> 5)) * 512 + ((t4 >> 3) & 1) * 256 + (ch & 31) * 8 + (t4 & 4))) = w; }
+#pragma unroll
+                    for (int e = 0; e < 4; ++e) { float a = s0[e], b = q0[e];
+#pragma unroll
+                        for (int o = 1; o < 16; o <<= 1) { a += __shfl_xor(a, o); b += __shfl_xor(b, o); }
+                        if (fr == 0) stats[(size_t)(t4 + e) * 4 + slot] = (f32x2){a, b}; }
+                    asm volatile("" ::: "memory");
+                }
         }
     }
 };
@@ -419,15 +434,27 @@
     for (int j = 0; j < 4; ++j) { const f32x4 q = gr[64 * j]; o[64 * j] = v[j] * r * q; }
 }
 
-__device__ __forceinline__ void attn_unit(int b, int c, const bf16_t* Q, const bf16_t* Kb, const bf16_t* VT, bf16_t* AS, const float* relb, LAS float* tab, LAS unsigned char* qlds, int wid, int lane) {
+constexpr float ATT_THR = 6.0f;
+constexpr int TABN = 320, TAB_BYTES = 4 * TABN * 4;
+__device__ __forceinline__ float halfmax(float m) { auto rr = __builtin_amdgcn_permlane32_swap(__float_as_uint(m), __float_as_uint(m), false, false); return fmaxf(__uint_as_float(rr[0]), __uint_as_float(rr[1])); }
+#define MX3(a, b, c) __builtin_fmaxf(__builtin_fmaxf((a), (b)), (c))
+template <int VAR> __device__ __forceinline__ void attn_unit(int b, int c, const bf16_t* Q, const bf16_t* Kb, const bf16_t* VT, bf16_t* AS, const float* relb, LAS float* tab, LAS unsigned char* qlds, int wid, int lane) {
     const int r32 = lane & 31, hi = lane >> 5;
-    for (int i = lane; i < 257; i += 64) tab[i] = relb[wid * 257 + i] * LOG2E;
+    const int t0 = b * SEQ + 64 * c;
+    const int kt0 = c >= 8 ? 0 : 8 - c;
+    const bf16_t* kptr = Kb + ((ptrdiff_t)((t0 - 512) >> 5) * 8 + wid) * 2048 + lane * 8;
+    const bf16_t* vptr = VT + ((ptrdiff_t)((t0 - 512) >> 6) * 8 + wid) * 4096 + lane * 8;
+    bf16x8 kf[2][4];
+#pragma unroll
+    for (int kh = 0; kh < 2; ++kh)
+#pragma unroll
+        for (int d0 = 0; d0 < 4; ++d0) kf[kh][d0] = *(const bf16x8*)(kptr + (2 * kt0 + kh) * 16384 + d0 * 512);
+    for (int i = lane; i < 4 * TABN; i += 64) { const int cc = i / TABN, k = i - cc * TABN; int e = 319 - (k + cc); e = e < 0 ? 0 : (e > 256 ? 256 : e); tab[i] = relb[wid * 257 + e] * LOG2E; }
     const float c256 = relb[wid * 257 + 256] * LOG2E;
-    const int t0 = b * SEQ + 64 * c;
 #pragma unroll
     for (int qb = 0; qb < 2; ++qb)
 #pragma unroll
-        for (int d0 = 0; d0 < 4; ++d0) *(LAS bf16x8*)(qlds + (qb * 4 + d0) * 1024 + lane * 16) = *(const bf16x8*)(Q + (size_t)(t0 + 32 * qb + r32) * 512 + 64 * wid + 16 * d0 + 8 * hi);
+        for (int d0 = 0; d0 < 4; ++d0) *(LAS bf16x8*)(qlds + (qb * 4 + d0) * 1024 + lane * 16) = *(const bf16x8*)(Q + ((size_t)((t0 >> 5) + qb) * 8 + wid) * 2048 + d0 * 512 + lane * 8);
     f32x16 o[2][2];
 #pragma unroll
     for (int db = 0; db < 2; ++db)
@@ -435,42 +462,62 @@
         for (int qb = 0; qb < 2; ++qb)
 #pragma unroll
             for (int r = 0; r < 16; ++r) o[db][qb][r] = 0.f;
-    float mrun[2] = {-1e30f, -1e30f}, lrun[2] = {0.f, 0.f};
-    const int kt0 = c >= 8 ? 0 : 8 - c;
+    float mref[2] = {-1e30f, -1e30f}, lrun[2] = {0.f, 0.f};
     for (int kt = kt0; kt < 9; ++kt) {
-        const int kbase = t0 - 512 + 64 * kt;
-        bf16x8 kf[2][4];
-#pragma unroll
-        for (int kh = 0; kh < 2; ++kh)
-#pragma unroll
-            for (int d0 = 0; d0 < 4; ++d0) kf[kh][d0] = *(const bf16x8*)(Kb + (size_t)(kbase + 32 * kh + r32) * 512 + 64 * wid + 16 * d0 + 8 * hi);
+        bf16x8 vf[2][2][2];
+#pragma unroll
+        for (int db = 0; db < 2; ++db)
+#pragma unroll
+            for (int kh = 0; kh < 2; ++kh)
+#pragma unroll
+                for (int s = 0; s < 2; ++s) vf[db][kh][s] = *(const bf16x8*)(vptr + ((VAR & 1) ? kt0 : kt) * 32768 + ((db * 2 + kh) * 2 + s) * 512);
         u32x4 pk[2][2][2];
         LAS unsigned char* qp = qlds + lane * 16; asm volatile("" : "+v"(qp));
 #pragma unroll
         for (int qb = 0; qb < 2; ++qb) {
-            f32x16 p0, p1;
-            if (kt < 6) {
-#pragma unroll
-                for (int r = 0; r < 16; ++r) { p0[r] = c256; p1[r] = c256; }
-            } else {
-                const int base = 640 + 32 * qb + r32 - 64 * kt - 4 * hi;
-#pragma unroll
-                for (int r = 0; r < 16; ++r) { const int i0 = base - ((r & 3) + 8 * (r >> 2)); p0[r] = tab[i0 > 256 ? 256 : i0]; const int i1 = i0 - 32; p1[r] = tab[i1 > 256 ? 256 : i1]; }
-            }
-#pragma unroll
-            for (int d0 = 0; d0 < 4; ++d0) { const bf16x8 qfr = *(const LAS bf16x8*)(qp + (qb * 4 + d0) * 1024);
-                p0 = __builtin_amdgcn_mfma_f32_32x32x16_bf16(kf[0][d0], qfr, p0, 0, 0, 0); p1 = __builtin_amdgcn_mfma_f32_32x32x16_bf16(kf[1][d0], qfr, p1, 0, 0, 0); }
-            float mx = fmaxf(p0[0], p1[0]);
-#pragma unroll
-            for (int r = 1; r < 16; ++r) mx = fmaxf(mx, fmaxf(p0[r], p1[r]));
-            mx = fmaxf(mx, __shfl_xor(mx, 32));
-            const float mnew = fmaxf(mrun[qb], mx), alpha = fexp2(mrun[qb] - mnew); mrun[qb] = mnew;
-            float rs = 0.f;
-#pragma unroll
-            for (int r = 0; r < 16; ++r) { p0[r] = fexp2(p0[r] - mnew); p1[r] = fexp2(p1[r] - mnew); rs += p0[r] + p1[r]; }
-            lrun[qb] = lrun[qb] * alpha + rs;
-#pragma unroll
-            for (int r = 0; r < 16; ++r) { o[0][qb][r] *= alpha; o[1][qb][r] *= alpha; }
+            f32x16 p0, p1; float cadd;
+            if (kt < 6) { cadd = c256;
+                const f32x16 z = {0.f, 0.f, 0.f, 0.f, 0.f, 0.f, 0.f, 0.f, 0.f, 0.f, 0.f, 0.f, 0.f, 0.f, 0.f, 0.f};
+                { const bf16x8 qfr = *(const LAS bf16x8*)(qp + (qb * 4) * 1024);
+                  p0 = __builtin_amdgcn_mfma_f32_32x32x16_bf16(kf[0][0], qfr, z, 0, 0, 0); p1 = __builtin_amdgcn_mfma_f32_32x32x16_bf16(kf[1][0], qfr, z, 0, 0, 0); }
+#pragma unroll
+                for (int d0 = 1; d0 < 4; ++d0) { const bf16x8 qfr = *(const LAS bf16x8*)(qp + (qb * 4 + d0) * 1024);
+                    p0 = __builtin_amdgcn_mfma_f32_32x32x16_bf16(kf[0][d0], qfr, p0, 0, 0, 0); p1 = __builtin_amdgcn_mfma_f32_32x32x16_bf16(kf[1][d0], qfr, p1, 0, 0, 0); }
+            } else { cadd = 0.f;
+                const int a0 = 319 - (640 + 32 * qb + r32 - 64 * kt - 4 * hi), sh = a0 & 3;
+                const LAS f32x4* tp = (const LAS f32x4*)(tab + sh * TABN + (a0 & ~3));
+#pragma unroll
+                for (int g4 = 0; g4 < 4; ++g4) { const f32x4 v0 = tp[2 * g4], v1 = tp[2 * g4 + 8];
+#pragma unroll
+                    for (int e = 0; e < 4; ++e) { p0[4 * g4 + e] = v0[e]; p1[4 * g4 + e] = v1[e]; } }
+#pragma unroll
+                for (int d0 = 0; d0 < 4; ++d0) { const bf16x8 qfr = *(const LAS bf16x8*)(qp + (qb * 4 + d0) * 1024);
+                    p0 = __builtin_amdgcn_mfma_f32_32x32x16_bf16(kf[0][d0], qfr, p0, 0, 0, 0); p1 = __builtin_amdgcn_mfma_f32_32x32x16_bf16(kf[1][d0], qfr, p1, 0, 0, 0); }
+            }
+            if (qb == 1) {
+                const int ktn = (VAR & 1) ? kt0 : (kt < 8 ? kt + 1 : 8);
+                __builtin_amdgcn_sched_barrier(0);
+#pragma unroll
+                for (int kh = 0; kh < 2; ++kh)
+#pragma unroll
+                    for (int d0 = 0; d0 < 4; ++d0) kf[kh][d0] = *(const bf16x8*)(kptr + (2 * ktn + kh) * 16384 + d0 * 512);
+                __builtin_amdgcn_sched_barrier(0);
+            }
+            float ma = MX3(p0[0], p0[1], p1[0]), mb = MX3(p0[2], p0[3], p1[1]); ma = MX3(ma, p1[2], p1[3]);
+#pragma unroll
+            for (int r = 4; r < 16; r += 4) { ma = MX3(ma, p0[r], p0[r + 1]); mb = MX3(mb, p0[r + 2], p0[r + 3]); ma = MX3(ma, p1[r], p1[r + 1]); mb = MX3(mb, p1[r + 2], p1[r + 3]); }
+            const float mx = halfmax(fmaxf(ma, mb)) + cadd;
+            if (__any(mx - mref[qb] > ATT_THR)) {
+                const float nref = (mx - mref[qb] > ATT_THR) ? mx : mref[qb], alpha = fexp2(mref[qb] - nref);
+                mref[qb] = nref; lrun[qb] *= alpha;
+#pragma unroll
+                for (int r = 0; r < 16; ++r) { o[0][qb][r] *= alpha; o[1][qb][r] *= alpha; }
+            }
+            const float sub = mref[qb] - cadd;
+            float rs0 = 0.f, rs1 = 0.f;
+#pragma unroll
+            for (int r = 0; r < 16; ++r) { if (VAR & 2) { p0[r] = p0[r] - sub; p1[r] = p1[r] - sub; } else { p0[r] = fexp2(p0[r] - sub); p1[r] = fexp2(p1[r] - sub); } rs0 += p0[r]; rs1 += p1[r]; }
+            lrun[qb] += rs0 + rs1;
 #pragma unroll
             for (int s = 0; s < 2; ++s) {
                 pk[qb][0][s] = (u32x4){pk_bf16(p0[8 * s], p0[8 * s + 1]), pk_bf16(p0[8 * s + 2], p0[8 * s + 3]), pk_bf16(p0[8 * s + 4], p0[8 * s + 5]), pk_bf16(p0[8 * s + 6], p0[8 * s + 7])};
@@ -478,19 +525,13 @@
             }
         }
 #pragma unroll
-        for (int db = 0; db < 2; ++db) {
-            bf16x8 vf[2][2];
-#pragma unroll
-            for (int kh = 0; kh < 2; ++kh)
-#pragma unroll
-                for (int s = 0; s < 2; ++s) vf[kh][s] = *(const bf16x8*)(VT + (size_t)(64 * wid + 32 * db + r32) * M + kbase + 32 * kh + 16 * s + 8 * hi);
+        for (int db = 0; db < 2; ++db)
 #pragma unroll
             for (int qb = 0; qb < 2; ++qb)
 #pragma unroll
                 for (int kh = 0; kh < 2; ++kh)
 #pragma unroll
-                    for (int s = 0; s < 2; ++s) o[db][qb] = __builtin_amdgcn_mfma_f32_32x32x16_bf16(vf[kh][s], __builtin_bit_cast(bf16x8, pk[qb][kh][s]), o[db][qb], 0, 0, 0);
-        }
+                    for (int s = 0; s < 2; ++s) { if (VAR & 8) { o[db][qb][0] += __uint_as_float(pk[qb][kh][s].x) + __uint_as_float((unsigned)vf[db][kh][s][0]); } else o[db][qb] = __builtin_amdgcn_mfma_f32_32x32x16_bf16(vf[db][kh][s], __builtin_bit_cast(bf16x8, pk[qb][kh][s]), o[db][qb], 0, 0, 0); }
     }
 #pragma unroll
     for (int qb = 0; qb < 2; ++qb) {
@@ -500,50 +541,63 @@
         for (int db = 0; db < 2; ++db)
 #pragma unroll
             for (int g4 = 0; g4 < 4; ++g4) { u32x2 w; w.x = pk_bf16(o[db][qb][4 * g4] * inv, o[db][qb][4 * g4 + 1] * inv); w.y = pk_bf16(o[db][qb][4 * g4 + 2] * inv, o[db][qb][4 * g4 + 3] * inv);
-                *(u32x2*)(orow + 32 * db + 8 * g4) = w; }
-    }
-}
-
-__device__ __forceinline__ void sgu_unit(int n, int g, const bf16_t* VGT, const bf16_t* UG, const f32x2* stats, const bf16_t* SGWb, const float* R2, const float* bs, const float* lng, const float* lnb,
-                                         bf16_t* AS, LAS f32x2* st, int tid, int wid, int lane) {
-    const int r32 = lane & 31, hi = lane >> 5, tok0 = 128 * n;
-    __syncthreads();
-    if (tid < 128) { const f32x2* sp = stats + (size_t)(tok0 + tid) * 4; const f32x2 a = sp[0], b = sp[1], c = sp[2], d = sp[3];
+                if (!(VAR & 4) || inv == 12345.678f) *(u32x2*)(orow + 32 * db + 8 * g4) = w; }
+    }
+}
+#undef MX3
+
+__device__ __forceinline__ void sgu_task(int task, const bf16_t* VGT, const bf16_t* UG, const f32x2* stats, const bf16_t* SGWb, const float* R2, const float* bs, const float* lng, const float* lnb,
+                                         bf16_t* AS, LAS f32x2* st  , int lane) {
+    const int r32 = lane & 31, hi = lane >> 5;
+    const int cb = task & 3, g = (task >> 2) & 3, n = task >> 4, tok0 = 128 * n;
+    const bf16_t* vrow = VGT + ((size_t)(tok0 >> 4) * 16 + g * 4 + cb) * 512 + lane * 8;
+    u32x4 raw[8];
+#pragma unroll
+    for (int s = 0; s < 8; ++s) raw[s] = *(const u32x4*)(vrow + s * 8192);
+#pragma unroll
+    for (int j = 0; j < 2; ++j) { const f32x2* sp = stats + (size_t)(tok0 + lane + 64 * j) * 4; const f32x2 a = sp[0], b = sp[1], c = sp[2], d = sp[3];
         const float S = (a.x + b.x) + (c.x + d.x), Q2 = (a.y + b.y) + (c.y + d.y), mu = S * (1.f / SW), var = fmaxf(Q2 * (1.f / SW) - mu * mu, 0.f);
-        st[tid] = (f32x2){mu, 1.0f / sqrtf(var + EPS)}; }
-    __syncthreads();
-    const int cb = wid >> 1;
-    const bf16_t* vrow = VGT + (size_t)(128 * g + 32 * cb + r32) * M + tok0 + 8 * hi;
-    for (int tbi = 0; tbi < 2; ++tbi) {
-        const int tb = 2 * (wid & 1) + tbi;
-        f32x16 acc;
-#pragma unroll
-        for (int r = 0; r < 16; ++r) acc[r] = 0.f;
-        const bf16_t* wrow = SGWb + (size_t)(g * 128 + 32 * tb + r32) * 128 + 8 * hi;
-        const int nsteps = 2 * (tb + 1);
-        for (int s = 0; s < nsteps; ++s) {
-            const u32x4 raw = *(const u32x4*)(vrow + 16 * s);
-            const LAS f32x4* sp = (const LAS f32x4*)(st + 16 * s + 8 * hi);
-            const f32x4 m01 = sp[0], m23 = sp[1], m45 = sp[2], m67 = sp[3];
-            u32x4 a;
-            a.x = pk_bf16((bf_lo(raw.x) - m01[0]) * m01[1], (bf_hi(raw.x) - m01[2]) * m01[3]);
-            a.y = pk_bf16((bf_lo(raw.y) - m23[0]) * m23[1], (bf_hi(raw.y) - m23[2]) * m23[3]);
-            a.z = pk_bf16((bf_lo(raw.z) - m45[0]) * m45[1], (bf_hi(raw.z) - m45[2]) * m45[3]);
-            a.w = pk_bf16((bf_lo(raw.w) - m67[0]) * m67[1], (bf_hi(raw.w) - m67[2]) * m67[3]);
-            const bf16x8 wf = *(const bf16x8*)(wrow + 16 * s);
-            acc = __builtin_amdgcn_mfma_f32_32x32x16_bf16(__builtin_bit_cast(bf16x8, a), wf, acc, 0, 0, 0);
-        }
-        const int t = 32 * tb + r32;
-        const float r2t = R2[g * 128 + t], bst = bs[g * 128 + t];
-        const size_t tok = (size_t)(tok0 + t);
-#pragma unroll
-        for (int q4 = 0; q4 < 4; ++q4) { const int ch = 128 * g + 32 * cb + 8 * q4 + 4 * hi;
-            const f32x4 lg = *(const f32x4*)(lng + ch), lb = *(const f32x4*)(lnb + ch);
-            const u32x2 ug = *(const u32x2*)(UG + tok * 512 + ch);
-            const float v0 = bf_lo(ug.x) * (lg[0] * acc[4 * q4] + lb[0] * r2t + bst), v1 = bf_hi(ug.x) * (lg[1] * acc[4 * q4 + 1] + lb[1] * r2t + bst);
-            const float v2 = bf_lo(ug.y) * (lg[2] * acc[4 * q4 + 2] + lb[2] * r2t + bst), v3 = bf_hi(ug.y) * (lg[3] * acc[4 * q4 + 3] + lb[3] * r2t + bst);
-            u32x2 w; w.x = pk_bf16(v0, v1); w.y = pk_bf16(v2, v3);
-            *(u32x2*)(AS + tok * D + 512 + ch) = w; }
+        st[lane + 64 * j] = (f32x2){mu, 1.0f / sqrtf(var + EPS)}; }
+    bf16x8 af[8];
+#pragma unroll
+    for (int s = 0; s < 8; ++s) {
+        const LAS f32x4* sp = (const LAS f32x4*)(st + 16 * s + 8 * hi);
+        const f32x4 m01 = sp[0], m23 = sp[1], m45 = sp[2], m67 = sp[3];
+        u32x4 a;
+        a.x = pk_bf16((bf_lo(raw[s].x) - m01[0]) * m01[1], (bf_hi(raw[s].x) - m01[2]) * m01[3]);
+        a.y = pk_bf16((bf_lo(raw[s].y) - m23[0]) * m23[1], (bf_hi(raw[s].y) - m23[2]) * m23[3]);
+        a.z = pk_bf16((bf_lo(raw[s].z) - m45[0]) * m45[1], (bf_hi(raw[s].z) - m45[2]) * m45[3]);
+        a.w = pk_bf16((bf_lo(raw[s].w) - m67[0]) * m67[1], (bf_hi(raw[s].w) - m67[2]) * m67[3]);
+        af[s] = __builtin_bit_cast(bf16x8, a);
+    }
+#pragma unroll
+    for (int tp = 0; tp < 2; ++tp) {
+        bf16x8 wf[2][8];
+#pragma unroll
+        for (int tbi = 0; tbi < 2; ++tbi)
+#pragma unroll
+            for (int s = 0; s < 8; ++s) wf[tbi][s] = *(const bf16x8*)(SGWb + (((g * 4 + 2 * tp + tbi) * 8 + s) * 512) + lane * 8);
+#pragma unroll
+        for (int tbi = 0; tbi < 2; ++tbi) {
+            const int t = 32 * (2 * tp + tbi) + r32;
+            const size_t tok = (size_t)(tok0 + t);
+            const float r2t = R2[g * 128 + t], bst = bs[g * 128 + t];
+            u32x2 ugv[4];
+#pragma unroll
+            for (int q4 = 0; q4 < 4; ++q4) ugv[q4] = *(const u32x2*)(UG + tok * KP + 128 * g + 32 * cb + 8 * q4 + 4 * hi);
+            f32x16 acc;
+#pragma unroll
+            for (int r = 0; r < 16; ++r) acc[r] = 0.f;
+#pragma unroll
+            for (int s = 0; s < 8; ++s) acc = __builtin_amdgcn_mfma_f32_32x32x16_bf16(af[s], wf[tbi][s], acc, 0, 0, 0);
+#pragma unroll
+            for (int q4 = 0; q4 < 4; ++q4) { const int ch = 128 * g + 32 * cb + 8 * q4 + 4 * hi;
+                const f32x4 lg = *(const f32x4*)(lng + ch), lb = *(const f32x4*)(lnb + ch);
+                const float v0 = bf_lo(ugv[q4].x) * (lg[0] * acc[4 * q4] + lb[0] * r2t + bst), v1 = bf_hi(ugv[q4].x) * (lg[1] * acc[4 * q4 + 1] + lb[1] * r2t + bst);
+                const float v2 = bf_lo(ugv[q4].y) * (lg[2] * acc[4 * q4 + 2] + lb[2] * r2t + bst), v3 = bf_hi(ugv[q4].y) * (lg[3] * acc[4 * q4 + 3] + lb[3] * r2t + bst);
+                u32x2 w; w.x = pk_bf16(v0, v1); w.y = pk_bf16(v2, v3);
+                *(u32x2*)(AS + tok * D + 512 + ch) = w; }
+        }
     }
 }
 
@@ -587,7 +641,7 @@
 #define P_R2   ((float*)(ws + WS_R2))
     const int gw = vcu * NWAVES + wid, NGW = G * NWAVES;
 
-    if (PHON(0) && IN(0)) {
+    if (PHON(0) && IN(0)) { for (int rep_ = 0; rep_ < (PROBE_REP == 0 ? 2 : 1); ++rep_) {
         LAS float* scr = (LAS float*)(lds + wid * 16384);
         constexpr int I_IN = 16 * 144, I_BA = 8 * 32, I_BS = 8 * 32, I_OUT = 16 * 32, I_FI = 16 * 176, I_FO = 44 * 32, I_LAYER = I_IN + I_BA + I_BS + I_OUT + I_FI + I_FO;
         for (int it = gw; it < DEPTH * I_LAYER; it += NGW) {
@@ -604,63 +658,76 @@
         }
         for (int row = gw; row < DEPTH * 4 * 128; row += NGW) { const int t = row & 127; const float* wr_ = args.in[6] + (size_t)row * 128;
             const float a = (lane <= t) ? wr_[lane] : 0.f, b = (lane + 64 <= t) ? wr_[lane + 64] : 0.f;
-            P_SGWB[(size_t)row * 128 + lane] = (bf16_t)(pk_bf16(a, 0.f) & 0xffffu); P_SGWB[(size_t)row * 128 + lane + 64] = (bf16_t)(pk_bf16(b, 0.f) & 0xffffu);
+            { const int lg = row >> 7;
+              bf16_t* fb = P_SGWB + (size_t)((lg * 4 + (t >> 5)) * 8) * 512 + (t & 31) * 8;
+              fb[(lane >> 4) * 512 + ((lane >> 3) & 1) * 256 + (lane & 7)] = (bf16_t)(pk_bf16(a, 0.f) & 0xffffu);
+              fb[((lane + 64) >> 4) * 512 + ((lane >> 3) & 1) * 256 + (lane & 7)] = (bf16_t)(pk_bf16(b, 0.f) & 0xffffu); }
             const float s = wave_sum(a + b); if (lane == 0) P_R2[row] = s; }
         for (int m = gw; m < M; m += NGW) rms_row_bf16(x + (size_t)m * D, args.in[1], P_XN + (size_t)m * D, lane);
+        }
         SEAM(0);
     }
     for (int l = 0; l < DEPTH; ++l) {
         const int pb = 1 + 8 * l;
         unsigned char* wl = ws + WS_W + (size_t)l * W_LAYER;
-        if (PHON(1) && IN(pb + 0)) {
+        if (PHON(1) && IN(pb + 0)) { for (int rep_ = 0; rep_ < (PROBE_REP == pb + 0 ? 2 : 1); ++rep_) {
             Sched1 S{P_XN, (const bf16_t*)(wl + W_IN), G, bx};
-            Epi1 E{P_Q, P_K, P_VT, P_UG, P_VGT, P_G0, P_G1, args.in[10] + (size_t)l * 2 * D, P_STATS};
+            Epi1 E{ws, args.in[10] + (size_t)l * 2 * D};
             pg8::gemm_phase<Epi1, Sched1>(lds, D, S, E);
+            }
             SEAM(pb + 0);
         }
-        if (PHON(2) && IN(pb + 1)) {
+        if (PHON(2) && IN(pb + 1)) { for (int rep_ = 0; rep_ < (PROBE_REP == pb + 1 ? 2 : 1); ++rep_) {
             int tid = threadIdx.x; asm volatile("" : "+v"(tid));
             const int lane = tid & 63, wid = __builtin_amdgcn_readfirstlane(tid >> 6);
-            for (int uu = vcu; uu < 256; uu += G) attn_unit(uu >> 6, uu & 63, P_Q, P_K, P_VT, P_XN, args.in[3] + (size_t)l * NH * 257, (LAS float*)(lds + wid * 2048), lds + 65536 + wid * 8192, wid, lane);
-            for (int uu = vcu; uu < 512; uu += G) sgu_unit(uu >> 2, uu & 3, P_VGT, P_UG, P_STATS, P_SGWB + (size_t)l * 4 * 128 * 128, P_R2 + l * 512, args.in[7] + l * 512, args.in[4] + l * SW, args.in[5] + l * SW,
-                                                           P_XN, (LAS f32x2*)(lds + 32768), tid, wid, lane);
+            if (rep_ == 1 && PROBE_SUB >= 16) { for (int uu = vcu; uu < 256; uu += G) attn_unit<(PROBE_SUB & 15) | 4>(uu >> 6, uu & 63, P_Q, P_K, P_VT, P_XN, args.in[3] + (size_t)l * NH * 257, (LAS float*)(lds + wid * TAB_BYTES), lds + 65536 + wid * 8192, wid, lane); }
+            else if (rep_ == 0 || PROBE_SUB != 2) for (int uu = vcu; uu < 256; uu += G) attn_unit<0>(uu >> 6, uu & 63, P_Q, P_K, P_VT, P_XN, args.in[3] + (size_t)l * NH * 257, (LAS float*)(lds + wid * TAB_BYTES), lds + 65536 + wid * 8192, wid, lane);
+            if (rep_ == 0 || (PROBE_SUB != 1 && PROBE_SUB < 16)) for (int task = vcu * NWAVES + wid; task < 2048; task += G * NWAVES) sgu_task(task, P_VGT, P_UG, P_STATS, P_SGWB + (size_t)l * 4 * 128 * 128, P_R2 + l * 512, args.in[7] + l * 512, args.in[4] + l * SW, args.in[5] + l * SW,
+                                                           P_XN, (LAS f32x2*)(lds + 49152 + wid * 1024), lane);
+            }
             SEAM(pb + 1);
         }
-        if (PHON(3) && IN(pb + 2)) {
+        if (PHON(3) && IN(pb + 2)) { for (int rep_ = 0; rep_ < (PROBE_REP == pb + 2 ? 2 : 1); ++rep_) {
             SchedN S{P_XN, (const bf16_t*)(wl + W_BR), D, 4, 256, G, bx};
             Epi2 E{P_G0, P_G1, P_MG};
             pg8::gemm_phase<Epi2, SchedN>(lds, D, S, E);
+            }
             SEAM(pb + 2);
         }
-        if (PHON(4) && IN(pb + 3)) {
+        if (PHON(4) && IN(pb + 3)) { for (int rep_ = 0; rep_ < (PROBE_REP == pb + 3 ? 2 : 1); ++rep_) {
             SchedN S{P_MG, (const bf16_t*)(wl + W_OUT), D, 4, 256, G, bx};
             Epi3 E{l == 0 ? x : (const float*)H, H};
             pg8::gemm_phase<Epi3, SchedN>(lds, D, S, E);
+            }
             SEAM(pb + 3);
         }
-        if (PHON(5) && IN(pb + 4)) {
+        if (PHON(5) && IN(pb + 4)) { for (int rep_ = 0; rep_ < (PROBE_REP == pb + 4 ? 2 : 1); ++rep_) {
             int lane = threadIdx.x & 63; asm volatile("" : "+v"(lane));
             for (int m = gw; m < M; m += NGW) rms_row_bf16(H + (size_t)m * D, args.in[12] + l * D, P_XN + (size_t)m * D, lane);
+            }
             SEAM(pb + 4);
         }
-        if (PHON(6) && IN(pb + 5)) {
+        if (PHON(6) && IN(pb + 5)) { for (int rep_ = 0; rep_ < (PROBE_REP == pb + 5 ? 2 : 1); ++rep_) {
             SchedN S{P_XN, (const bf16_t*)(wl + W_FI), D, 22, 128, G, bx};
             Epi4 E{P_ACT};
             pg8::gemm_phase<Epi4, SchedN>(lds, D, S, E);
+            }
             SEAM(pb + 5);
         }
-        if (PHON(7) && IN(pb + 6)) {
+        if (PHON(7) && IN(pb + 6)) { for (int rep_ = 0; rep_ < (PROBE_REP == pb + 6 ? 2 : 1); ++rep_) {
             SchedN S{P_ACT, (const bf16_t*)(wl + W_FO), DFF, 4, 256, G, bx};
-            Epi3 E{H, H};
+            Epi3 E{H, rep_ == 0 ? H : (float*)(ws + 184 * MiB)};
             pg8::gemm_phase<Epi3, SchedN>(lds, DFF, S, E);
+            }
             SEAM(pb + 6);
         }
-        if (PHON(8) && IN(pb + 7)) {
+        if (PHON(8) && IN(pb + 7)) { for (int rep_ = 0; rep_ < (PROBE_REP == pb + 7 ? 2 : 1); ++rep_) {
             int lane = threadIdx.x & 63; asm volatile("" : "+v"(lane));
-            if (l + 1 < DEPTH) { for (int m = gw; m < M; m += NGW) rms_row_bf16(H + (size_t)m * D, args.in[1] + (l + 1) * D, P_XN + (size_t)m * D, lane); SEAM(pb + 7); }
+            if (l + 1 < DEPTH) { for (int m = gw; m < M; m += NGW) rms_row_bf16(H + (size_t)m * D, args.in[1] + (l + 1) * D, P_XN + (size_t)m * D, lane); if (rep_ + 1 == (PROBE_REP == pb + 7 ? 2 : 1)) SEAM(pb + 7); }
             else { for (int m = gw; m < M; m += NGW) rms_row_f32(H + (size_t)m * D, args.in[15], H + (size_t)m * D, lane); }
-        }
-    }
+        } }
+    }
+    if (MK_LAUNCHES == 1) for (int i_ = 0; i_ < PROBE_BARS; ++i_) xcd_barrier(bar);
 #undef IN
 #undef SEAM
 }
```
